# Kernel tuning notes

Hardware: AMD Instinct MI355X
Metric: run time of the kernel (lower is better)

Reference implementation:

```python
"""Interleaved hybrid trunk for a diffusion / flow-matching generator over latent tokens.

Layer i uses token mixer (i mod 3): 0 = grouped-query attention with per-head q/k RMSNorm and
2-D axial rotary positions (context keys in the same softmax), 1 = multi-scale centred pooling
mixer (PoolFormer style), 2 = chunked spatial-gating MLP (gMLP style). Every layer is followed by a
gated ConvFFN (centred depthwise conv, width 3). adaLN-style modulation (shift/scale/gate) from
SiLU(c) for latent tokens and from SiLU(c_ctx) for context tokens, which use the same weights and
form an un-noised prefix read by the latent tokens.

Inputs:  x (BATCH, SEQ, D_MODEL), c (BATCH, D_MODEL), ctx (BATCH, CTX_LEN, D_MODEL), c_ctx (D_MODEL,)
         plus per-layer weights.
Output:  (BATCH, SEQ, D_MODEL) latent stream after the final RMSNorm.
"""
import jax, jax.numpy as jnp
from jax import lax

D_MODEL = 1024
BATCH = 4
SEQ = 4096
DEPTH = 4

GRID_W = 64
CTX_LEN = 256
N_MIXERS = 3
EPS = 1e-6
N_MOD = 6
N_HEADS = 16
HEAD_DIM = D_MODEL // N_HEADS
N_KV_HEADS = 4
Q_GROUP = N_HEADS // N_KV_HEADS
Q_BLOCK = 128
ROPE_THETA = 10000.0
POOL_WINDOWS = (2, 4, 8, 16)
N_POOL_GROUPS = len(POOL_WINDOWS)
POOL_GROUP_DIM = D_MODEL // N_POOL_GROUPS
SGU_CHUNK = 128
SGU_WIDTH = D_MODEL
SGU_GROUPS = 8
SGU_GROUP_DIM = SGU_WIDTH // SGU_GROUPS
FFN_HIDDEN = 2816
CONV_WIDTH = 3


def rmsnorm(x, g):
    xf = x.astype(jnp.float32)
    y = xf * lax.rsqrt(jnp.mean(xf * xf, axis=-1, keepdims=True) + EPS)
    return (y * g.astype(jnp.float32)).astype(x.dtype)


def modulation(vec, w, b):
    mod = (jax.nn.silu(vec) @ w + b)[:, None, :]
    return jnp.split(mod, N_MOD, axis=-1)


def modulate(h, shift, scale):
    return h * (1 + scale) + shift


def axial_tables(length, dtype):
    rows = length // GRID_W
    row = jnp.repeat(jnp.arange(rows), GRID_W).astype(jnp.float32)
    col = jnp.tile(jnp.arange(GRID_W), rows).astype(jnp.float32)
    n_freq = HEAD_DIM // 4
    freqs = ROPE_THETA ** (-jnp.arange(n_freq, dtype=jnp.float32) / n_freq)
    ang_r = row[:, None] * freqs
    ang_c = col[:, None] * freqs
    tab = lambda a: (jnp.cos(a)[None, :, None, :].astype(dtype), jnp.sin(a)[None, :, None, :].astype(dtype))
    return tab(ang_r), tab(ang_c)


def _rotate(u, cos, sin):
    n = u.shape[-1] // 2
    u1, u2 = u[..., :n], u[..., n:]
    return jnp.concatenate([u1 * cos - u2 * sin, u2 * cos + u1 * sin], axis=-1)


def rope_2d(x, tables):
    (cr, sr), (cc, sc) = tables
    half = HEAD_DIM // 2
    return jnp.concatenate([_rotate(x[..., :half], cr, sr), _rotate(x[..., half:], cc, sc)], axis=-1)


def attend(q, k, v):
    s = jnp.einsum('bqkgd,bskd->bkgqs', q, k).astype(jnp.float32) * (HEAD_DIM ** -0.5)
    p = jax.nn.softmax(s, axis=-1).astype(v.dtype)
    return jnp.einsum('bkgqs,bskd->bqkgd', p, v)


def attention_mixer(hx, hc, wqkv, q_gain, k_gain, wo, need_ctx):
    B, L, _ = hx.shape
    Lc = hc.shape[1]
    nq, nk = N_HEADS * HEAD_DIM, N_KV_HEADS * HEAD_DIM

    def project(h):
        qkv = h @ wqkv
        n = h.shape[1]
        q = qkv[..., :nq].reshape(B, n, N_HEADS, HEAD_DIM)
        k = qkv[..., nq:nq + nk].reshape(B, n, N_KV_HEADS, HEAD_DIM)
        v = qkv[..., nq + nk:].reshape(B, n, N_KV_HEADS, HEAD_DIM)
        return rmsnorm(q, q_gain), rmsnorm(k, k_gain), v

    qx, kx, vx = project(hx)
    qc, kc, vc = project(hc)
    tables = axial_tables(L, hx.dtype)
    qx, kx = rope_2d(qx, tables), rope_2d(kx, tables)

    k_all = jnp.concatenate([kc, kx], axis=1)
    v_all = jnp.concatenate([vc, vx], axis=1)
    nb = L // Q_BLOCK
    qb = qx.reshape(B, nb, Q_BLOCK, N_KV_HEADS, Q_GROUP, HEAD_DIM).transpose(1, 0, 2, 3, 4, 5)
    ob = lax.map(lambda q: attend(q, k_all, v_all), qb)
    ox = ob.transpose(1, 0, 2, 3, 4, 5).reshape(B, L, nq) @ wo
    if not need_ctx:
        return ox, None
    oc = attend(qc.reshape(B, Lc, N_KV_HEADS, Q_GROUP, HEAD_DIM), kc, vc).reshape(B, Lc, nq) @ wo
    return ox, oc


def pool_mixer(h, w, b, scale):
    B, L, C = h.shape
    cs = jnp.cumsum(h.astype(jnp.float32), axis=1)
    cs = jnp.concatenate([jnp.zeros((B, 1, C), jnp.float32), cs], axis=1)
    t = jnp.arange(L)
    outs = []
    for g, win in enumerate(POOL_WINDOWS):
        lo = jnp.maximum(t - win // 2, 0)
        hi = jnp.minimum(t + win - win // 2 - 1, L - 1)
        sl = cs[..., g * POOL_GROUP_DIM:(g + 1) * POOL_GROUP_DIM]
        s = jnp.take(sl, hi + 1, axis=1) - jnp.take(sl, lo, axis=1)
        cnt = (hi - lo + 1).astype(jnp.float32)[None, :, None]
        outs.append(s / cnt)
    pooled = jnp.concatenate(outs, axis=-1).astype(h.dtype) - h
    y = jnp.einsum('blgd,gde->blge', pooled.reshape(B, L, N_POOL_GROUPS, POOL_GROUP_DIM), w).reshape(B, L, C) + b
    return y * scale


def sgu_mixer(h, w_in, v_gain, w_s, b_s, w_out):
    B, L, _ = h.shape
    z = jax.nn.gelu(h @ w_in)
    u, v = z[..., :SGU_WIDTH], z[..., SGU_WIDTH:]
    v = rmsnorm(v, v_gain)
    nc = L // SGU_CHUNK
    vv = v.reshape(B, nc, SGU_CHUNK, SGU_GROUPS, SGU_GROUP_DIM)
    y = jnp.einsum('gmn,bcnge->bcmge', w_s, vv) + b_s.T[None, None, :, :, None]
    return (u * y.reshape(B, L, SGU_WIDTH)) @ w_out


def dwconv(a, w, b):
    L = a.shape[1]
    p = CONV_WIDTH // 2
    ap = jnp.pad(a, ((0, 0), (p, CONV_WIDTH - 1 - p), (0, 0)))
    return sum(ap[:, k:k + L] * w[k] for k in range(CONV_WIDTH)) + b


def conv_ffn(h, w_up, conv_w, conv_b, w_down):
    a = dwconv(h @ w_up, conv_w, conv_b)
    val, gate = a[..., :FFN_HIDDEN], a[..., FFN_HIDDEN:]
    return (jax.nn.silu(gate) * val) @ w_down


def setup_inputs(seed: int = 0) -> dict:
    key = jax.random.key(seed)
    ks = iter(jax.random.split(key, 32))
    D, F = D_MODEL, FFN_HIDDEN
    n_a = len(range(0, DEPTH, N_MIXERS))
    n_b = len(range(1, DEPTH, N_MIXERS))
    n_c = len(range(2, DEPTH, N_MIXERS))
    nrm = lambda shape, s: jax.random.normal(next(ks), shape, jnp.float32) * s
    gain = lambda shape: 1.0 + nrm(shape, 0.02)
    qkv_w = (N_HEADS + 2 * N_KV_HEADS) * HEAD_DIM
    return {
        "x": nrm((BATCH, SEQ, D), 1.0),
        "c": nrm((BATCH, D), 1.0),
        "ctx": nrm((BATCH, CTX_LEN, D), 1.0),
        "c_ctx": nrm((D,), 1.0),
        "ada_w": nrm((DEPTH, D, N_MOD * D), 0.5 * D ** -0.5),
        "ada_b": nrm((DEPTH, N_MOD * D), 0.02),
        "norm_w": gain((DEPTH, 2, D)),
        "attn_wqkv": nrm((n_a, D, qkv_w), D ** -0.5),
        "attn_q_gain": gain((n_a, HEAD_DIM)),
        "attn_k_gain": gain((n_a, HEAD_DIM)),
        "attn_wo": nrm((n_a, N_HEADS * HEAD_DIM, D), (N_HEADS * HEAD_DIM) ** -0.5),
        "pool_w": nrm((n_b, N_POOL_GROUPS, POOL_GROUP_DIM, POOL_GROUP_DIM), POOL_GROUP_DIM ** -0.5),
        "pool_b": nrm((n_b, D), 0.02),
        "pool_scale": 1.0 + nrm((n_b, D), 0.1),
        "sgu_w_in": nrm((n_c, D, 2 * SGU_WIDTH), D ** -0.5),
        "sgu_v_gain": gain((n_c, SGU_WIDTH)),
        "sgu_w_s": nrm((n_c, SGU_GROUPS, SGU_CHUNK, SGU_CHUNK), SGU_CHUNK ** -0.5),
        "sgu_b_s": 1.0 + nrm((n_c, SGU_GROUPS, SGU_CHUNK), 0.1),
        "sgu_w_out": nrm((n_c, SGU_WIDTH, D), SGU_WIDTH ** -0.5),
        "ffn_w_up": nrm((DEPTH, D, 2 * F), D ** -0.5),
        "ffn_conv_w": nrm((DEPTH, CONV_WIDTH, 2 * F), CONV_WIDTH ** -0.5),
        "ffn_conv_b": nrm((DEPTH, 2 * F), 0.02),
        "ffn_w_down": nrm((DEPTH, F, D), F ** -0.5),
        "final_norm": gain((D,)),
    }


def reference(x, c, ctx, c_ctx, ada_w, ada_b, norm_w, attn_wqkv, attn_q_gain, attn_k_gain, attn_wo,
              pool_w, pool_b, pool_scale, sgu_w_in, sgu_v_gain, sgu_w_s, sgu_b_s, sgu_w_out,
              ffn_w_up, ffn_conv_w, ffn_conv_b, ffn_w_down, final_norm):
    xc = ctx
    c_vec = c_ctx[None, :]
    for i in range(DEPTH):
        kind, j, last = i % N_MIXERS, i // N_MIXERS, i == DEPTH - 1
        sh1, sc1, g1, sh2, sc2, g2 = modulation(c, ada_w[i], ada_b[i])
        csh1, csc1, cg1, csh2, csc2, cg2 = modulation(c_vec, ada_w[i], ada_b[i])
        hx = modulate(rmsnorm(x, norm_w[i, 0]), sh1, sc1)
        hc = modulate(rmsnorm(xc, norm_w[i, 0]), csh1, csc1)
        if kind == 0:
            dx, dc = attention_mixer(hx, hc, attn_wqkv[j], attn_q_gain[j], attn_k_gain[j], attn_wo[j],
                                     need_ctx=not last)
        elif kind == 1:
            dx = pool_mixer(hx, pool_w[j], pool_b[j], pool_scale[j])
            dc = None if last else pool_mixer(hc, pool_w[j], pool_b[j], pool_scale[j])
        else:
            dx = sgu_mixer(hx, sgu_w_in[j], sgu_v_gain[j], sgu_w_s[j], sgu_b_s[j], sgu_w_out[j])
            dc = None if last else sgu_mixer(hc, sgu_w_in[j], sgu_v_gain[j], sgu_w_s[j], sgu_b_s[j], sgu_w_out[j])
        x = x + g1 * dx
        hx2 = modulate(rmsnorm(x, norm_w[i, 1]), sh2, sc2)
        x = x + g2 * conv_ffn(hx2, ffn_w_up[i], ffn_conv_w[i], ffn_conv_b[i], ffn_w_down[i])
        if not last:
            xc = xc + cg1 * dc
            hc2 = modulate(rmsnorm(xc, norm_w[i, 1]), csh2, csc2)
            xc = xc + cg2 * conv_ffn(hc2, ffn_w_up[i], ffn_conv_w[i], ffn_conv_b[i], ffn_w_down[i])
    return rmsnorm(x, final_norm)
```

## Files before the change

### kernel.hip

```cpp
#include <hip/hip_runtime.h>
#include <hip/hip_cooperative_groups.h>
#include <cstdio>
#include <cstdint>
namespace cg = cooperative_groups;

constexpr int D = 1024, NB = 4, L = 4096, LC = 256, DEPTH = 4;
constexpr int NLAT = NB * L, NCTX = NB * LC, NTOK = NLAT + NCTX;
constexpr int FF = 2816, FF2 = 5632;
constexpr int NH = 16, HD = 64, NKV = 4, QKVW = 1536;
constexpr float EPS = 1e-6f;
constexpr int NT = 512;
constexpr int NWAVES = 8;
constexpr int RP = 1152;
constexpr int RPP = 288;

#define LAS __attribute__((address_space(3)))
typedef unsigned short bf16_t;
typedef short bf16x8 __attribute__((ext_vector_type(8)));
typedef float f32x4 __attribute__((ext_vector_type(4)));
typedef unsigned u32x4 __attribute__((ext_vector_type(4)));
typedef unsigned u32x2 __attribute__((ext_vector_type(2)));

__device__ __forceinline__ unsigned f2bf(float f) { unsigned u = __builtin_bit_cast(unsigned, f); return (u + 0x7fffu + ((u >> 16) & 1u)) >> 16; }
typedef float f32x2_c __attribute__((ext_vector_type(2))); typedef __bf16 bf16x2_c __attribute__((ext_vector_type(2)));
__device__ __forceinline__ unsigned pk2(float lo, float hi) { f32x2_c v = {lo, hi}; bf16x2_c b = __builtin_convertvector(v, bf16x2_c); return __builtin_bit_cast(unsigned, b); }
typedef _Float16 h16x2_c __attribute__((ext_vector_type(2)));
__device__ __forceinline__ unsigned pkh2(float lo, float hi) { unsigned a, b; asm("v_cvt_f16_f32 %0, %1" : "=v"(a) : "v"(lo)); asm("v_cvt_f16_f32 %0, %1" : "=v"(b) : "v"(hi));
    return (a & 0xffffu) | (b << 16); }
__device__ __forceinline__ f32x4 unpkh4(u32x2 w) {
    float a, b, c, d; const unsigned hx = w.x >> 16, hy = w.y >> 16;
    asm("v_cvt_f32_f16 %0, %1" : "=v"(a) : "v"(w.x)); asm("v_cvt_f32_f16 %0, %1" : "=v"(b) : "v"(hx));
    asm("v_cvt_f32_f16 %0, %1" : "=v"(c) : "v"(w.y)); asm("v_cvt_f32_f16 %0, %1" : "=v"(d) : "v"(hy));
    return (f32x4){a, b, c, d};
}
__device__ __forceinline__ float bf2f(unsigned short b) { return __builtin_bit_cast(float, (unsigned)b << 16); }

namespace pg8 {
constexpr int BM = 256, BK = 64, HALF = 128, HTB = HALF * BK * 2, STAGE_BYTES = 8 * HTB, NXCD = 8, WGM = 8;
__host__ __device__ __forceinline__ int lds_byte(int r, int c) { const int st = (r >> 4) * 2 + (c >> 5), rr = r & 15, cc = c & 31, ob = rr * 64 + cc * 2; return st * 1024 + (ob ^ (((ob >> 9) & 1) << 5)); }
__host__ __device__ __forceinline__ void stage_rc(int b, int& R, int& C) { const int st = b / 1024, sb = b % 1024, swz = sb ^ (((sb >> 9) & 1) << 5); R = (st >> 1) * 16 + swz / 64; C = (st & 1) * 32 + (swz % 64) / 2; }

struct Unit { int pm, pn; int kt0, nkt  ; int rng  ; int role  ; };
struct Gemm { const bf16_t* A; const bf16_t* Bt; int lda, ldb, K; size_t a_pn_step, b_unit_step, b_half_step; };

struct StaticOrder {
    int nM, nN, nwg, G, c;
    __host__ __device__ __forceinline__ void init(int M, int N, int G_, int c_) { nM = M / BM; nN = N / BM; nwg = nM * nN; G = G_; c = c_; }
    __host__ __device__ __forceinline__ bool next(int i, Unit& u) const {
        const long Lx = (long)i * G + c; if (Lx >= nwg) return false;
        int wgid = (int)Lx; { const int q = nwg / NXCD, r = nwg % NXCD, xcd = wgid % NXCD, off = wgid / NXCD; wgid = (xcd < r ? xcd * (q + 1) : r * (q + 1) + (xcd - r) * q) + off; }
        const int nig = WGM * nN, gid = wgid / nig, fm = gid * WGM, gsz = (nM - fm) < WGM ? (nM - fm) : WGM;
        u.pm = fm + ((wgid % nig) % gsz); u.pn = (wgid % nig) / gsz; u.kt0 = 0; u.nkt = 0; u.rng = 0; u.role = 0; return true;
    }
};


struct StreamOrder {
    int nN, nkt, nblk, r, s, e;
    int mode;
    __host__ __device__ __forceinline__ void init(int M, int N, int K, int G, int c, int mode_) { mode = mode_; const int nM = M / BM; nN = N / BM; nkt = K / BK; nblk = nM * nN / 16;
        const int x = c % 8, i = c / 8; r = (G == 256) ? (2 * x + (i & 1)) + 16 * (i >> 1) : c;
        const long q = (long)nM * nN * nkt / 4; s = 4 * (int)((long)r * q / G); e = 4 * (int)((long)(r + 1) * q / G); }
    __host__ __device__ __forceinline__ bool next(int i, Unit& u) const {
        const bool has_tail = (s % nkt) != 0;
        if (mode == 0) { if (i > 0 || !has_tail) return false; } else if (has_tail) ++i;
        int p = s; for (int k = 0; k < i; ++k) { const int ue = (p / nkt + 1) * nkt; p = ue < e ? ue : e; }
        if (p >= e) return false;
        const int ui = p / nkt, kt0 = p % nkt, ue = (ui + 1) * nkt, pe = ue < e ? ue : e;
        const int k = ui / nblk, j = ui % nblk, ncb = nN / 4, jb = j / ncb, jc = j % ncb;
        u.pm = 4 * jb + (k & 3); u.pn = 4 * jc + (k >> 2); u.kt0 = kt0; u.nkt = pe - p; u.rng = r; u.role = (kt0 == 0 && pe == ue) ? 0 : (kt0 > 0 ? 1 : 2);
        return true;
    }
};

template <class Epi, class Sched, bool ALIGN_EPI>
__device__ __forceinline__ void gemm_phase(LAS unsigned char* lds, const Gemm g, const Sched& S, const Epi& E) {
    int tid = threadIdx.x; asm volatile("" : "+v"(tid));
    const int wid = __builtin_amdgcn_readfirstlane(tid >> 6), lane = tid & 63, wr = wid >> 2, wc = wid & 3, fr = lane & 15, fq = lane >> 4;
    int K = g.K; asm volatile("" : "+s"(K));
    const int nt_full = K / BK;
    unsigned voffA[2], voffB[2];
#pragma unroll
    for (int i = 0; i < 2; ++i) { int R, C; stage_rc(tid * 16 + i * 8192, R, C); const int Rb = Epi::brow(R);
        voffA[i] = (unsigned)(R * g.lda + C) * 2u; voffB[i] = (unsigned)(Rb * g.ldb + C) * 2u; }
    const size_t kstep = (size_t)(BK * 2);
    const size_t hstepA = (size_t)HALF * g.lda * 2, tstepA = 2 * hstepA, hstepB = g.b_half_step;
    const unsigned ldsw = (unsigned)wid * 1024u;
    const int aoff = lds_byte(wr * 64 + fr, fq * 8), boff = lds_byte(wc * 32 + fr, fq * 8);
#define PG8_SA(b, h) (((b) * 2 + (h)) * HTB)
#define PG8_SB(b, h) ((4 + (b) * 2 + (h)) * HTB)
#define PG8_STAGE(bufoff, gbase, voff) do { _Pragma("unroll") for (int _i = 0; _i < 2; ++_i) \
        __builtin_amdgcn_global_load_lds((const unsigned*)((const char*)(gbase) + (voff)[_i]), (LAS unsigned*)(lds + (bufoff) + ldsw + _i * 8192), 16, 0, 0); } while (0)
#define PG8_LDA(dst, b, h) do { _Pragma("unroll") for (int m = 0; m < 4; ++m) _Pragma("unroll") for (int k = 0; k < 2; ++k) dst[m][k] = *(const LAS bf16x8*)(lds + PG8_SA(b, h) + aoff + m * 2048 + k * 1024); } while (0)
#define PG8_LDB(dst, b, h) do { _Pragma("unroll") for (int n = 0; n < 2; ++n) _Pragma("unroll") for (int k = 0; k < 2; ++k) dst[n][k] = *(const LAS bf16x8*)(lds + PG8_SB(b, h) + boff + n * 2048 + k * 1024); } while (0)
#define PG8_MMA(ai, bj, At, Bt) do { __builtin_amdgcn_s_setprio(1); _Pragma("unroll") for (int m = 0; m < 4; ++m) _Pragma("unroll") for (int n = 0; n < 2; ++n) _Pragma("unroll") for (int k = 0; k < 2; ++k) \
        acc[ai][bj][m][n] = __builtin_amdgcn_mfma_f32_16x16x32_bf16(Bt[n][k], At[m][k], acc[ai][bj][m][n], 0, 0, 0); __builtin_amdgcn_s_setprio(0); } while (0)
#define PG8_WAIT_V(n) asm volatile("s_waitcnt vmcnt(" #n ")" ::: "memory")
#define PG8_WAIT_L(n) asm volatile("s_waitcnt lgkmcnt(" #n ")" ::: "memory")
#define PG8_BAR __builtin_amdgcn_s_barrier()
#define PG8_SCHED __builtin_amdgcn_sched_barrier(0)
    Unit cur, nxt; int ui = 0;
    if (!S.next(0, cur)) return;
    f32x4 acc[2][2][4][2];
#pragma unroll
    for (int a = 0; a < 2; ++a)
#pragma unroll
        for (int b = 0; b < 2; ++b)
#pragma unroll
            for (int m = 0; m < 4; ++m)
#pragma unroll
                for (int n = 0; n < 2; ++n) acc[a][b][m][n] = (f32x4){0.f, 0.f, 0.f, 0.f};
    bf16x8 At[4][2], B0[2][2], B1[2][2];
    const char* cA = (const char*)g.A + (size_t)cur.pm * tstepA + (size_t)cur.pn * g.a_pn_step + (size_t)cur.kt0 * kstep; const char* cB = (const char*)g.Bt + (size_t)cur.pn * g.b_unit_step + (size_t)cur.kt0 * kstep;
    int nt = cur.nkt ? cur.nkt : nt_full;
    { int l2 = threadIdx.x; asm volatile("" : "+v"(l2)); l2 &= 63; E.prefetch(cur, wid, l2, 0); }
    PG8_STAGE(PG8_SB(0, 0), cB, voffB); PG8_STAGE(PG8_SB(0, 1), cB + hstepB, voffB); PG8_STAGE(PG8_SA(0, 0), cA, voffA); PG8_STAGE(PG8_SA(0, 1), cA + hstepA, voffA);
    if (wr == 1) PG8_BAR;
    PG8_WAIT_V(2); PG8_BAR;
    PG8_STAGE(PG8_SB(1, 0), cB + kstep, voffB); PG8_STAGE(PG8_SA(1, 0), cA + kstep, voffA); PG8_STAGE(PG8_SB(1, 1), cB + hstepB + kstep, voffB);
    PG8_WAIT_V(6); PG8_BAR;
    for (;;) {
        const bool has_next = S.next(ui + 1, nxt);
        const char* nA = has_next ? (const char*)g.A + (size_t)nxt.pm * tstepA + (size_t)nxt.pn * g.a_pn_step + (size_t)nxt.kt0 * kstep : cA; const char* nB = has_next ? (const char*)g.Bt + (size_t)nxt.pn * g.b_unit_step + (size_t)nxt.kt0 * kstep : cB;
        for (int t = 0; t < nt; t += 2) {
            const bool last = (t == nt - 2);
            const char* a1 = cA + (size_t)(t + 1) * kstep;
            const char* a2 = last ? nA : cA + (size_t)(t + 2) * kstep; const char* b2 = last ? nB : cB + (size_t)(t + 2) * kstep;
            const char* a3 = a2 + kstep; const char* b3 = b2 + kstep;
            PG8_LDB(B0, 0, 0); PG8_LDB(B1, 0, 1); PG8_SCHED; PG8_LDA(At, 0, 0); PG8_STAGE(PG8_SA(1, 1), a1 + hstepA, voffA);
            PG8_WAIT_V(8); PG8_WAIT_L(0); PG8_BAR; PG8_MMA(0, 0, At, B0); PG8_MMA(0, 1, At, B1); PG8_BAR; PG8_SCHED;
            PG8_LDA(At, 0, 1); PG8_STAGE(PG8_SB(0, 0), b2, voffB); PG8_STAGE(PG8_SB(0, 1), b2 + hstepB, voffB); PG8_STAGE(PG8_SA(0, 0), a2, voffA);
            PG8_WAIT_V(8); PG8_WAIT_L(0); PG8_BAR; PG8_MMA(1, 0, At, B0); PG8_MMA(1, 1, At, B1); PG8_BAR; PG8_SCHED;
            PG8_LDB(B0, 1, 0); PG8_LDB(B1, 1, 1); PG8_SCHED; PG8_LDA(At, 1, 0); PG8_STAGE(PG8_SA(0, 1), a2 + hstepA, voffA);
            PG8_WAIT_V(8); PG8_WAIT_L(0); PG8_BAR; PG8_MMA(0, 0, At, B0); PG8_MMA(0, 1, At, B1); PG8_BAR; PG8_SCHED;
            PG8_LDA(At, 1, 1); PG8_STAGE(PG8_SB(1, 0), b3, voffB); PG8_STAGE(PG8_SB(1, 1), b3 + hstepB, voffB); PG8_STAGE(PG8_SA(1, 0), a3, voffA);
            PG8_WAIT_V(8); PG8_WAIT_L(0); PG8_BAR; PG8_MMA(1, 0, At, B0); PG8_MMA(1, 1, At, B1); PG8_BAR; PG8_SCHED;
        }
        if constexpr (ALIGN_EPI) { if (wr == 0) PG8_BAR; }
        { int t2 = threadIdx.x; asm volatile("" : "+v"(t2));
          const int wid2 = __builtin_amdgcn_readfirstlane(t2 >> 6), lane2 = t2 & 63; E(acc, cur, wid2 >> 2, wid2 & 3, lane2 & 15, lane2 >> 4, ui & 1); }
        if (!has_next) break;
#pragma unroll
        for (int a = 0; a < 2; ++a)
#pragma unroll
            for (int b = 0; b < 2; ++b)
#pragma unroll
                for (int m = 0; m < 4; ++m)
#pragma unroll
                    for (int n = 0; n < 2; ++n) acc[a][b][m][n] = (f32x4){0.f, 0.f, 0.f, 0.f};
        cur = nxt; cA = nA; cB = nB; ++ui; nt = cur.nkt ? cur.nkt : nt_full;
        { int l2 = threadIdx.x; asm volatile("" : "+v"(l2)); l2 &= 63; E.prefetch(cur, wid, l2, ui & 1); }
        if constexpr (ALIGN_EPI) { if (wr == 1) PG8_BAR; }
    }
    PG8_WAIT_V(0);
    if constexpr (!ALIGN_EPI) { if (wr == 0) PG8_BAR; }
    PG8_BAR;
#undef PG8_SA
#undef PG8_SB
#undef PG8_STAGE
#undef PG8_LDA
#undef PG8_LDB
#undef PG8_MMA
#undef PG8_WAIT_V
#undef PG8_WAIT_L
#undef PG8_BAR
#undef PG8_SCHED
}
}

namespace attn_body {
using s16x4 = __attribute__((ext_vector_type(4))) short;
using f32x16 = __attribute__((ext_vector_type(16))) float;
constexpr int DM = RP, KP = 256, NW = 8, QBLK = 32, QB = 256, KVBLK = 64;
__device__ __forceinline__ int crow(int r, int hi) { return (r & 3) + 8 * (r >> 2) + 4 * hi; }
#define SBAR() __builtin_amdgcn_sched_barrier(0)
constexpr int NSLOT = 3, SLOTB = 8192;
constexpr int LDS_K = 0, LDS_V = NSLOT * SLOTB, LDS_WS = 2 * NSLOT * SLOTB, LDS_OST = LDS_WS + NW * 64 * 4, LDS_QST = LDS_OST + NW * 4096, LDS_BYTES_A = LDS_QST + NW * 4096;
constexpr float C2 = 0.125f * 1.4426950408889634f;
__device__ __forceinline__ void glds16(const void* gsrc, unsigned lds_dst) { unsigned keep;
    asm volatile("s_mov_b32 %0, m0\n\ts_mov_b32 m0, %2\n\ts_nop 0\n\tglobal_load_lds_dwordx4 %1, off\n\ts_mov_b32 m0, %0" : "=&s"(keep) : "v"(gsrc), "s"(lds_dst) : "memory"); }
typedef float f32x2_t __attribute__((ext_vector_type(2))); typedef __bf16 bf16x2_t __attribute__((ext_vector_type(2)));
__device__ __forceinline__ unsigned cvtpk_s(float lo, float hi) { f32x2_t v = {lo, hi}; bf16x2_t b = __builtin_convertvector(v, bf16x2_t); return __builtin_bit_cast(unsigned, b); }
#define WAIT_BAR(N) asm volatile("s_waitcnt vmcnt(" #N ") lgkmcnt(0)\n\ts_barrier" ::: "memory")
__device__ __forceinline__ void qkt(f32x16& p0, f32x16& p1, const char* Kslot, const bf16x8* qr, const f32x16& negm, int r32, int hi) {
    const int kb0 = r32 * 128 + ((hi ^ ((r32 >> 1) & 7)) * 16);
#pragma unroll
    for (int d0 = 0; d0 < 4; ++d0) {
        const bf16x8 b0 = *reinterpret_cast<const bf16x8*>(Kslot + (kb0 ^ (32 * d0)));
        const bf16x8 b1 = *reinterpret_cast<const bf16x8*>(Kslot + (kb0 ^ (32 * d0)) + 4096);
        if (d0 == 0) { p0 = __builtin_amdgcn_mfma_f32_32x32x16_bf16(b0, qr[0], negm, 0, 0, 0); p1 = __builtin_amdgcn_mfma_f32_32x32x16_bf16(b1, qr[0], negm, 0, 0, 0); }
        else { p0 = __builtin_amdgcn_mfma_f32_32x32x16_bf16(b0, qr[d0], p0, 0, 0, 0); p1 = __builtin_amdgcn_mfma_f32_32x32x16_bf16(b1, qr[d0], p1, 0, 0, 0); } }
}
typedef __attribute__((address_space(3))) const char* lds_cptr;
typedef short v4i16_t __attribute__((ext_vector_type(4)));
#define KLD(p) (*(const __attribute__((address_space(3))) bf16x8*)(p))
__device__ __forceinline__ void kload2(bf16x8* kf, lds_cptr kbase, int kb0, int slot, int j) { const lds_cptr kp = kbase + ((kb0 ^ (32 * j)) + slot); kf[2 * j] = KLD(kp); kf[2 * j + 1] = KLD(kp + 4096); }
__device__ __forceinline__ void kload8(bf16x8* kf, lds_cptr kbase, int kb0, int slot) { kload2(kf, kbase, kb0, slot, 0); kload2(kf, kbase, kb0, slot, 1); kload2(kf, kbase, kb0, slot, 2); kload2(kf, kbase, kb0, slot, 3); }
__device__ __forceinline__ s16x4 vtr(lds_cptr p) { return __builtin_bit_cast(s16x4, __builtin_amdgcn_ds_read_tr16_b64_v4i16((__attribute__((address_space(3))) v4i16_t*)p)); }
__device__ __forceinline__ void pv(f32x16* o, int vb, bf16x8 pa0, bf16x8 pa1, bf16x8 pa2, bf16x8 pa3) {
#pragma unroll
    for (int d0 = 0; d0 < 2; ++d0) { s16x4 lo[4], hi[4];
#pragma unroll
        for (int ks = 0; ks < 4; ++ks) {
            asm volatile("ds_read_b64_tr_b16 %0,%1 offset:%c2" : "=&v"(lo[ks]) : "v"(vb), "i"(d0 * 4096 + ks * 1024) : "memory");
            asm volatile("ds_read_b64_tr_b16 %0,%1 offset:%c2" : "=&v"(hi[ks]) : "v"(vb), "i"(d0 * 4096 + ks * 1024 + 512) : "memory"); }
        asm volatile("s_waitcnt lgkmcnt(0)" ::: "memory"); SBAR();
#define PK(k) (bf16x8){lo[k][0], lo[k][1], lo[k][2], lo[k][3], hi[k][0], hi[k][1], hi[k][2], hi[k][3]}
        o[d0] = __builtin_amdgcn_mfma_f32_32x32x16_bf16(pa0, PK(0), o[d0], 0, 0, 0);
        o[d0] = __builtin_amdgcn_mfma_f32_32x32x16_bf16(pa1, PK(1), o[d0], 0, 0, 0);
        o[d0] = __builtin_amdgcn_mfma_f32_32x32x16_bf16(pa2, PK(2), o[d0], 0, 0, 0);
        o[d0] = __builtin_amdgcn_mfma_f32_32x32x16_bf16(pa3, PK(3), o[d0], 0, 0, 0);
#undef PK
    }
}
__device__ __forceinline__ void attn_unit(int qrow0, int h, int nh, int krow0, int kvh, int NT, float m2, bf16_t* Q, const bf16_t* __restrict__ K, const bf16_t* __restrict__ V, char* shm) {
    int tid = threadIdx.x; asm volatile("" : "+v"(tid));
    const int lane = tid & 63, r32 = lane & 31, hi = lane >> 5; const int wid = __builtin_amdgcn_readfirstlane(tid >> 6);
    const bf16_t* Qw = Q + (size_t)(qrow0 + wid * QBLK) * DM + h * 64;
    const bf16_t* Kh = K + (size_t)krow0 * KP + kvh * 64; const bf16_t* Vh = V + (size_t)krow0 * KP + kvh * 64;
    const unsigned lds0 = (unsigned)(uintptr_t)shm;
    float* wsf = (float*)(shm + LDS_WS) + wid * 64;
    const int kkey = 8 * wid + (lane >> 3);
    const bf16_t* ksrc = Kh + (long)kkey * KP + (((lane & 7) ^ ((kkey >> 1) & 7)) * 8);
    const bf16_t* vsrc = Vh + (long)(16 * (wid & 3) + (lane >> 2)) * KP + (wid >> 2) * 32 + (lane & 3) * 8;
    const unsigned kdst = lds0 + LDS_K + wid * 1024, vdst = lds0 + LDS_V + wid * 1024;
#define DMA_K(t, slot) glds16(ksrc + (long)(t) * KVBLK * KP, (unsigned)__builtin_amdgcn_readfirstlane(kdst + (slot)))
#define DMA_V(t, slot) glds16(vsrc + (long)(t) * KVBLK * KP, (unsigned)__builtin_amdgcn_readfirstlane(vdst + (slot)))
    const int TT = nh * NT; int kt3 = 4 % NT, vt1 = 2 % NT;
    const unsigned qst = lds0 + LDS_QST + wid * 4096;
#define DMA_Q(hh) do { const bf16_t* qn_ = Q + (size_t)(qrow0 + wid * QBLK) * DM + (hh) * 64 + (long)r32 * DM + hi * 8; _Pragma("unroll") for (int d0 = 0; d0 < 4; ++d0) glds16(qn_ + d0 * 16, (unsigned)__builtin_amdgcn_readfirstlane(qst + d0 * 1024)); } while (0)
    const int vb0 = (int)(lds0 + LDS_V) + ((lane >> 4) & 1) * 32 + (lane & 3) * 8 + (4 * hi + ((lane & 15) >> 2)) * 64;
    const char* Kbase = shm + LDS_K; bf16x8 kf[8];
    const lds_cptr shm3 = (lds_cptr)shm; const lds_cptr kbase = shm3 + LDS_K; const int kb0 = r32 * 128 + ((hi ^ ((r32 >> 1) & 7)) * 16); const lds_cptr vp0 = shm3 + LDS_V + ((lane >> 4) & 1) * 32 + (lane & 3) * 8 + (4 * hi + ((lane & 15) >> 2)) * 64;
    DMA_K(0, 0); DMA_V(0, 0); DMA_K(1, SLOTB);
    bf16x8 qr[4];
#pragma unroll
    for (int d0 = 0; d0 < 4; ++d0) qr[d0] = *reinterpret_cast<const bf16x8*>(&Qw[(long)r32 * DM + d0 * 16 + hi * 8]);
    float l_reg = 0.f; f32x16 o[2]; o[0] = f32x16{}; o[1] = f32x16{}; f32x16 negm;
#pragma unroll
    for (int r = 0; r < 16; ++r) negm[r] = -m2;
    asm volatile("" : "+v"(negm));
    f32x16 pA0, pA1, pB0, pB1;
    int sl_prev = 0, sl_cur = 0, sl_next = SLOTB;
#define ROT() do { sl_prev = sl_cur; sl_cur = sl_next; sl_next = (sl_next == (NSLOT - 1) * SLOTB) ? 0 : sl_next + SLOTB; } while (0)
    if (nh > 1) DMA_Q(h + 1);
    DMA_K(2, 2 * SLOTB);
    WAIT_BAR(3);
    qkt(pA0, pA1, Kbase, qr, negm, r32, hi);
#pragma unroll
    for (int r = 0; r < 16; ++r) { pA0[r] = __builtin_amdgcn_exp2f(pA0[r]); pA1[r] = __builtin_amdgcn_exp2f(pA1[r]); }
    WAIT_BAR(0);
    DMA_K(3, 0); DMA_V(1, SLOTB);
    ROT();
    kload8(kf, kbase, kb0, sl_cur);
    WAIT_BAR(2);
    s16x4 vlo[8], vhi[8]; u32x4 pw0, pw1, pw2, pw3;
#define PKW(P, B) cvtpk_s(P[B], P[B + 1])
#define PAF(k) __builtin_bit_cast(bf16x8, pw##k)
#define VFR(i) (bf16x8){vlo[i][0], vlo[i][1], vlo[i][2], vlo[i][3], vhi[i][0], vhi[i][1], vhi[i][2], vhi[i][3]}
#define PIN(x) asm volatile("" : "+v"(x))
#define GAPA(MF, A0, A1, A2, A3, W0, W1, PW) do { MF; sacc += A0; sacc += A1; sacc += A2; sacc += A3; PIN(sacc); W0; W1; PIN(PW); SBAR(); } while (0)
#define EX(v) __builtin_amdgcn_exp2f(v)
#define GAPB(MF, X, B) do { MF; X[B] = EX(X[B]); X[B + 1] = EX(X[B + 1]); X[B + 2] = EX(X[B + 2]); X[B + 3] = EX(X[B + 3]); PIN(X); SBAR(); } while (0)
#define VRD(i) do { vlo[i] = vtr(vp_ + (((i) >> 2) * 4096 + ((i) & 3) * 1024)); vhi[i] = vtr(vp_ + (((i) >> 2) * 4096 + ((i) & 3) * 1024 + 512)); } while (0)
#define KRD(G, j) do { if (G) { kload2(kf, kbase, kb0, sl_next, j); SBAR(); } } while (0)
#define MF32(a, b, c) __builtin_amdgcn_mfma_f32_32x32x16_bf16(a, b, c, 0, 0, 0)
#define STEP(C0, C1, P0, P1, t, GK, GV, GL) do { SBAR(); \
    const lds_cptr vp_ = vp0 + sl_prev; \
    VRD(0); SBAR(); float sacc = (P0[0] + P0[1]); \
    GAPA(C0 = MF32(kf[0], qr[0], negm), P0[2], P0[3], P0[4], P0[5],     pw0[0] = PKW(P0, 0), pw0[1] = PKW(P0, 2), pw0); \
    VRD(4); SBAR(); GAPA(C1 = MF32(kf[1], qr[0], negm), P0[6], P0[7], P0[8], P0[9],     pw0[2] = PKW(P0, 4), pw0[3] = PKW(P0, 6), pw0); \
    VRD(1); SBAR(); GAPA(C0 = MF32(kf[2], qr[1], C0),   P0[10], P0[11], P0[12], P0[13], pw1[0] = PKW(P0, 8), pw1[1] = PKW(P0, 10), pw1); \
    VRD(5); SBAR(); GAPA(C1 = MF32(kf[3], qr[1], C1),   P0[14], P0[15], P1[0], P1[1],   pw1[2] = PKW(P0, 12), pw1[3] = PKW(P0, 14), pw1); \
    VRD(2); SBAR(); GAPA(C0 = MF32(kf[4], qr[2], C0),   P1[2], P1[3], P1[4], P1[5],     pw2[0] = PKW(P1, 0), pw2[1] = PKW(P1, 2), pw2); \
    VRD(6); SBAR(); GAPA(C1 = MF32(kf[5], qr[2], C1),   P1[6], P1[7], P1[8], P1[9],     pw2[2] = PKW(P1, 4), pw2[3] = PKW(P1, 6), pw2); \
    VRD(3); SBAR(); GAPA(C0 = MF32(kf[6], qr[3], C0),   P1[10], P1[11], P1[12], P1[13], pw3[0] = PKW(P1, 8), pw3[1] = PKW(P1, 10), pw3); \
    VRD(7); SBAR(); GAPA(C1 = MF32(kf[7], qr[3], C1),   P1[14], P1[15], 0.f, 0.f,       pw3[2] = PKW(P1, 12), pw3[3] = PKW(P1, 14), pw3); \
    l_reg += sacc; \
    if (GK) { DMA_K(kt3, sl_cur); } if (GV) { DMA_V(vt1, sl_next); } kt3 = (kt3 + 1 == NT) ? 0 : kt3 + 1; vt1 = (vt1 + 1 == NT) ? 0 : vt1 + 1; \
    SBAR(); \
    GAPB(o[0] = MF32(PAF(0), VFR(0), o[0]), C0, 0); \
    GAPB(o[1] = MF32(PAF(0), VFR(4), o[1]), C0, 4); \
    KRD(GL, 0); GAPB(o[0] = MF32(PAF(1), VFR(1), o[0]), C0, 8); \
    KRD(GL, 1); GAPB(o[1] = MF32(PAF(1), VFR(5), o[1]), C0, 12); \
    KRD(GL, 2); GAPB(o[0] = MF32(PAF(2), VFR(2), o[0]), C1, 0); \
    KRD(GL, 3); GAPB(o[1] = MF32(PAF(2), VFR(6), o[1]), C1, 4); \
    GAPB(o[0] = MF32(PAF(3), VFR(3), o[0]), C1, 8); \
    GAPB(o[1] = MF32(PAF(3), VFR(7), o[1]), C1, 12); \
    } while (0)
#define FINALIZE(hh) do { \
    { auto rr = __builtin_amdgcn_permlane32_swap(__float_as_uint(l_reg), __float_as_uint(l_reg), false, false); l_reg = __uint_as_float(rr[0]) + __uint_as_float(rr[1]); } \
    if (hi == 0) wsf[32 + r32] = l_reg; asm volatile("s_waitcnt lgkmcnt(0)" ::: "memory"); \
    float rli[16]; \
    _Pragma("unroll") for (int r = 0; r < 16; ++r) rli[r] = __builtin_amdgcn_rcpf(wsf[32 + crow(r, hi)]); \
    bf16_t* Ow = Q + (size_t)(qrow0 + wid * QBLK) * DM + (hh) * 64; \
    { bf16_t* stg = (bf16_t*)(shm + LDS_OST) + wid * 2048; \
      _Pragma("unroll") for (int r = 0; r < 16; ++r) { const int orow = crow(r, hi); \
          _Pragma("unroll") for (int d0 = 0; d0 < 2; ++d0) stg[orow * 64 + d0 * 32 + r32] = (bf16_t)f2bf(o[d0][r] * rli[r]); } \
      asm volatile("s_waitcnt lgkmcnt(0)" ::: "memory"); \
      _Pragma("unroll") for (int i = 0; i < 4; ++i) { const int row = i * 8 + (lane >> 3), ch = lane & 7; const u32x4 v = *(const u32x4*)(stg + row * 64 + ch * 8); *(u32x4*)(Ow + (long)row * DM + ch * 8) = v; } \
      asm volatile("s_waitcnt lgkmcnt(0)" ::: "memory"); } } while (0)
    int t = 1, hcur = h;
    for (int m = 0; m < nh; ++m) {
        const bool lasth = (m == nh - 1); const int lim = lasth ? TT - 5 : (m + 1) * NT - 1;
        for (; t < lim; t += 2) {
            STEP(pB0, pB1, pA0, pA1, t, true, true, true);     WAIT_BAR(2); ROT();
            STEP(pA0, pA1, pB0, pB1, t + 1, true, true, true); WAIT_BAR(2); ROT();
        }
        if (!lasth) {
            STEP(pB0, pB1, pA0, pA1, t, true, true, true);     WAIT_BAR(2); ROT();
#pragma unroll
            for (int d0 = 0; d0 < 4; ++d0) qr[d0] = *(const __attribute__((address_space(3))) bf16x8*)((lds_cptr)shm3 + LDS_QST + wid * 4096 + d0 * 1024 + lane * 16);
            STEP(pA0, pA1, pB0, pB1, t + 1, true, true, true); WAIT_BAR(2); ROT();
            FINALIZE(hcur);
            o[0] = f32x16{}; o[1] = f32x16{}; l_reg = 0.f;
            ++hcur; t += 2;
            if (hcur + 1 < h + nh) DMA_Q(hcur + 1);
        }
    }
#define ENDW(tt) do { if ((tt) + 3 < TT) { WAIT_BAR(2); } else if ((tt) + 2 < TT) { WAIT_BAR(1); } else { WAIT_BAR(0); } } while (0)
    for (; t + 1 < TT; t += 2) {
        STEP(pB0, pB1, pA0, pA1, t, (t + 3 < TT), (t + 1 < TT), (t + 1 < TT));         ENDW(t);     ROT();
        STEP(pA0, pA1, pB0, pB1, t + 1, (t + 4 < TT), (t + 2 < TT), (t + 2 < TT));     ENDW(t + 1); ROT();
    }
    STEP(pB0, pB1, pA0, pA1, TT - 1, false, false, false);
    { float sacc = pB0[0] + pB0[1];
#pragma unroll
      for (int r = 2; r < 16; ++r) sacc += pB0[r];
#pragma unroll
      for (int r = 0; r < 16; ++r) sacc += pB1[r];
      l_reg += sacc;
      pw0 = (u32x4){PKW(pB0, 0), PKW(pB0, 2), PKW(pB0, 4), PKW(pB0, 6)}; pw1 = (u32x4){PKW(pB0, 8), PKW(pB0, 10), PKW(pB0, 12), PKW(pB0, 14)}; pw2 = (u32x4){PKW(pB1, 0), PKW(pB1, 2), PKW(pB1, 4), PKW(pB1, 6)}; pw3 = (u32x4){PKW(pB1, 8), PKW(pB1, 10), PKW(pB1, 12), PKW(pB1, 14)};
      SBAR(); pv(o, vb0 + sl_cur, PAF(0), PAF(1), PAF(2), PAF(3)); }
#undef PKW
#undef PAF
#undef VFR
#undef PIN
#undef GAPA
#undef GAPB
#undef EX
#undef VRD
#undef KRD
#undef STEP
#undef ENDW
#undef MF32
    FINALIZE(hcur);
    asm volatile("s_waitcnt lgkmcnt(0)\n\ts_barrier" ::: "memory");
#undef FINALIZE
#undef DMA_K
#undef DMA_V
#undef ROT
}
#undef SBAR
#undef WAIT_BAR
}

constexpr size_t MiB = 1u << 20;
constexpr size_t WS_CTL = 0, CTL_ZERO_BYTES = 640 * 1024;
constexpr size_t WS_SFLAG = 64 * 1024, SFLAG_PHASE = 272 * 256, WS_ZERO = 32 * 1024  ;
constexpr size_t WS_MOD = 1 * MiB;
constexpr size_t WS_ROPE = 1 * MiB + 512 * 1024;
constexpr size_t WS_WQKV = 2 * MiB;
constexpr size_t WS_WO = 9 * MiB;
constexpr size_t WS_WPOOL = 14 * MiB;
constexpr size_t WS_WIN = 15 * MiB;
constexpr size_t WS_WOUT = 20 * MiB;
constexpr size_t WS_WUP = 23 * MiB;
constexpr size_t WS_WDN = 73 * MiB;
constexpr size_t WS_H = 95 * MiB;
constexpr size_t WS_BIG1 = 134 * MiB;
constexpr size_t WS_BIG2 = 230 * MiB;
constexpr size_t WS_PARTX = 302 * MiB;
constexpr size_t WS_BIASW = 303 * MiB;
constexpr size_t BW_QKV = 0, BW_WIN = 2 * 5 * 1536, BW_UP = BW_WIN + 5 * 2048;
constexpr size_t BW_CONVP = BW_UP + 4 * 5 * 5632  , BW_GAINP = BW_CONVP + 4 * 22 * 1024  , BW_END = BW_GAINP + 512;
static_assert(BW_END * 4 <= MiB, "BIASW region");
constexpr size_t WS_XB = 304 * MiB;
constexpr size_t WS_END = 343 * MiB;
constexpr size_t WS_SU = WS_BIG1, WS_SV = WS_BIG1 + 40 * MiB, WS_SPART = WS_BIG1 + 80 * MiB;
constexpr size_t WS_EDGE = WS_BIG2 + 60 * MiB;
constexpr size_t WS_Q = WS_BIG2, WS_K = WS_BIG2 + 40 * MiB, WS_V = WS_K + 10 * MiB;
static_assert((size_t)NTOK * FF * 2 <= 96 * MiB && (size_t)NTOK * RP * 2 <= 40 * MiB && WS_XB + (size_t)NTOK * RP * 2 <= WS_END && WS_H + (size_t)NTOK * RP * 2 <= WS_BIG1 && WS_WUP + (size_t)4 * FF2 * RP * 2 <= WS_WDN, "ws map");

constexpr int RING_BYTES = 131072, LDSCTL_OFF = RING_BYTES, MISC_OFF = LDSCTL_OFF + 320, XB_OFF = LDSCTL_OFF + 1024  ,
              PRM_OFF = XB_OFF + 12288  , PRM_STRIDE = 9728,
              ROPE_OFF = XB_OFF + 2048  , LDS_BYTES = PRM_OFF + 2 * PRM_STRIDE;
static_assert(LDS_BYTES <= 163840, "LDS");

#define XB_TMO      128
#define XB_XCNT(j)  (256  + 64 * (j))
#define XB_XSUB(j)  (1280 + 64 * (j))
#define XB_XGEN(j)  (2304 + 64 * (j))
#define XB_TOP      3328
#define XB_TOPGEN   3392
#define XCD_BAR_WORDS 3456
#define XB_SPIN_CAP (1u << 18)
__device__ __forceinline__ unsigned xb_ld(unsigned* p)              { return __hip_atomic_load(p, __ATOMIC_RELAXED, __HIP_MEMORY_SCOPE_AGENT); }
__device__ __forceinline__ unsigned xb_add(unsigned* p, unsigned v) { return __hip_atomic_fetch_add(p, v, __ATOMIC_RELAXED, __HIP_MEMORY_SCOPE_AGENT); }
__device__ __forceinline__ unsigned xb_xcc_id() { return (unsigned)__builtin_amdgcn_s_getreg((3 << 11) | 20) & 0xFu; }
#define XB_SPIN(cond, bar) do { unsigned _sp = 0; while (cond) { __builtin_amdgcn_s_sleep(1); \
    if ((++_sp & 255u) == 0u) { if (xb_ld(&(bar)[XB_TMO])) break; if (_sp > XB_SPIN_CAP) { atomicAdd(&(bar)[XB_TMO], 1u); break; } } } } while (0)
struct XcdBarrier { unsigned* bar; unsigned x; volatile LAS unsigned* st; };
__device__ __forceinline__ XcdBarrier xcd_barrier_post(unsigned* bar, volatile LAS unsigned* st) {
    XcdBarrier b; b.bar = bar; b.x = xb_xcc_id(); b.st = st;
    if (threadIdx.x == 0) (void)xb_add(&bar[XB_XCNT(b.x)], 1u);
    return b;
}
__device__ __forceinline__ void xcd_barrier_complete(unsigned* bar, unsigned x, unsigned& nloc, unsigned& nx) {
    const unsigned G = gridDim.x * gridDim.y * gridDim.z;
    unsigned sum, cnt, mine, sp = 0u;
    for (;;) {
        sum = 0u; cnt = 0u; mine = 0u;
#pragma unroll
        for (unsigned j = 0; j < 16; ++j) { const unsigned c = xb_ld(&bar[XB_XCNT(j)]); sum += c; cnt += (c > 0u) ? 1u : 0u; mine = (j == x) ? c : mine; }
        if (sum == G) break;
        __builtin_amdgcn_s_sleep(1);
        if ((++sp & 255u) == 0u) { if (xb_ld(&bar[XB_TMO])) break; if (sp > XB_SPIN_CAP) { atomicAdd(&bar[XB_TMO], 1u); break; } }
    }
    nloc = mine > 0u ? mine : 1u; nx = cnt > 0u ? cnt : 1u;
}
__device__ __forceinline__ void xcd_barrier(const XcdBarrier& b) {
    asm volatile("s_waitcnt vmcnt(0)" ::: "memory");
    __syncthreads();
    if (threadIdx.x == 0) {
        unsigned long long bar_u = (unsigned long long)b.bar; unsigned blo = __builtin_amdgcn_readfirstlane((unsigned)bar_u), bhi = __builtin_amdgcn_readfirstlane((unsigned)(bar_u >> 32));
        asm volatile("" : "+s"(blo), "+s"(bhi)); unsigned* bar = (unsigned*)(((unsigned long long)bhi << 32) | blo); unsigned bx = __builtin_amdgcn_readfirstlane(b.x); asm volatile("" : "+s"(bx));
        __builtin_amdgcn_s_waitcnt(0);
        unsigned nloc = b.st[0], nx = b.st[1];
        if (nloc == 0u) { xcd_barrier_complete(bar, bx, nloc, nx); b.st[0] = nloc; b.st[1] = nx; }
        const unsigned old = xb_add(&bar[XB_XSUB(bx)], 1u);
        const unsigned gen = old / nloc;
        if (old + 1u == (gen + 1u) * nloc) {
            __builtin_amdgcn_fence(__ATOMIC_RELEASE, "agent");
            asm volatile("s_waitcnt vmcnt(0)" ::: "memory");
            const unsigned og = xb_add(&bar[XB_TOP], 1u);
            const unsigned tg = og / nx;
            if (og + 1u == (tg + 1u) * nx) {
#pragma unroll
                for (unsigned j = 0; j < 16; ++j) (void)xb_add(&bar[XB_XGEN(j)], 1u);
                (void)xb_add(&bar[XB_TOPGEN], 1u);
            } else XB_SPIN(xb_ld(&bar[XB_TOPGEN]) <= tg, bar);
            __builtin_amdgcn_fence(__ATOMIC_ACQUIRE, "agent");
            asm volatile("s_waitcnt vmcnt(0)" ::: "memory");
        } else {
            XB_SPIN(xb_ld(&bar[XB_XGEN(bx)]) <= gen, bar);
            __builtin_amdgcn_fence(__ATOMIC_ACQUIRE, "agent");
            asm volatile("s_waitcnt vmcnt(0)" ::: "memory");
        }
    }
    __syncthreads();
}

struct Params { const float* in[24]; float* out; unsigned char* ws; };
enum { I_X = 0, I_C, I_CTX, I_CCTX, I_ADAW, I_ADAB, I_NORMW, I_WQKV, I_QG, I_KG, I_WO, I_POOLW, I_POOLB, I_POOLS, I_SWIN, I_SVG, I_SWS, I_SBS, I_SWOUT, I_WUP, I_CONVW, I_CONVB, I_WDN, I_FNORM };

struct Frame {
    unsigned char* ws; float* X;
    LAS unsigned char* lds3;
    float* lds;
};
__device__ __forceinline__ const float* inp(const Params& p, int k) { asm volatile("" : "+s"(k)); return p.in[k]; }
#define IN(k) inp(p, (k))
#define PHASE_IDS int tid = threadIdx.x; asm volatile("" : "+v"(tid)); const int lane = tid & 63, wave = __builtin_amdgcn_readfirstlane(tid >> 6); int bid = blockIdx.x; asm volatile("" : "+s"(bid)); const int G = gridDim.x; (void)lane; (void)wave; (void)bid; (void)G;
__device__ __forceinline__ unsigned char* wsp(unsigned char* ws, unsigned off) { asm volatile("" : "+s"(off)); return ws + off; }
#define WSP(T, off) ((T*)wsp(F.ws, (unsigned)(off)))

__device__ __forceinline__ float wave_sum(float v) {
#pragma unroll
    for (int o = 32; o > 0; o >>= 1) v += __shfl_xor(v, o);
    return v;
}
__device__ __forceinline__ int vidx(int r) { return r < NLAT ? r / L : 4; }
__device__ __forceinline__ float silu_f(float x) { return x / (1.f + expf(-x)); }


__device__ __forceinline__ void dma1k(const void* src, LAS unsigned char* dst, int lane) {
    __builtin_amdgcn_global_load_lds((const unsigned*)((const char*)src + lane * 16), (LAS unsigned*)dst, 16, 0, 0);
}
__device__ __forceinline__ void epi_sync() { asm volatile("s_waitcnt vmcnt(0) lgkmcnt(0)" ::: "memory"); __builtin_amdgcn_s_barrier(); asm volatile("" ::: "memory"); }
__device__ __forceinline__ void row_rs(const LAS float* prm, int rl_base, float (&rs)[2][4]) {
#pragma unroll
    for (int ai = 0; ai < 2; ++ai)
#pragma unroll
        for (int m = 0; m < 4; ++m) { const f32x4 q = *(const LAS f32x4*)(prm + (rl_base + ai * 128 + m * 16) * 4); rs[ai][m] = rsqrtf(((q[0] + q[1]) + (q[2] + q[3])) * (1.f / D) + EPS); }
}
template <bool POOL, bool FINM = false>
struct EpiResid {
    static __host__ __device__ __forceinline__ int brow(int R) { const int rho = R & 31, n = rho >> 4, i = rho & 15; return (R & ~31) + 8 * (i >> 2) + 4 * n + (i & 3); }
    bf16_t* X  ; const float* mod_layer; int part; const float* bias; const float* scale;
    bf16_t* Hn; float* PARTX; const float* nwn; const float* modn; int partn; LAS float* sred  ; LAS float* prm;
    static constexpr int FIN_TAG = 99;
    __device__ __forceinline__ void prefetch(const pg8::Unit& u, int wid, int lane, int pbuf) const {
        const int rt = u.pm * 256, v = rt >= NLAT ? 4 : rt / L; const unsigned c = u.pn * 256; LAS unsigned char* pb = (LAS unsigned char*)prm + pbuf * PRM_STRIDE;
        if (wid == 0) dma1k(mod_layer + ((size_t)v * 6 + part) * D + c, pb, lane);
        if (Hn != nullptr) { if (wid == 1) dma1k(nwn + c, pb + 1024, lane); if (wid == 2) dma1k(modn + ((size_t)v * 6 + partn) * D + c, pb + 2048, lane); }
        if (POOL) { if (wid == 3) dma1k(scale + c, pb + 3072, lane); if (wid == 4) dma1k(bias + c, pb + 4096, lane); }
    }
    __device__ __forceinline__ void operator()(const f32x4 (&acc)[2][2][4][2], const pg8::Unit& u, int wr, int wc, int fr, int fq, int pbuf) const {
        const LAS float* prm = this->prm + pbuf * (PRM_STRIDE / 4);
        const int rt = u.pm * 256; const bool isctx = rt >= NLAT; const int v = isctx ? 4 : rt / L;
        const bf16_t* src = X + (size_t)rt * RP; bf16_t* dst = X + (size_t)rt * RP;
        const int tid = (wr * 4 + wc) * 64 + fq * 16 + fr;
        const bool next = Hn != nullptr, fin = FINM && !next && partn == FIN_TAG, need_ss = next || fin;
        const int colu = wc * 32 + 8 * fq, col0 = u.pn * 256 + colu;
#define RES_LOAD(XV, g_) do { const int c_ = col0 + ((g_) >> 1) * 128; _Pragma("unroll") for (int m = 0; m < 4; ++m) \
            XV[m] = *(const u32x4*)(src + (unsigned)((wr * 64 + fr + ((g_) & 1) * 128 + m * 16) * RP + c_)); } while (0)
        u32x4 xA[4], xB[4];
        RES_LOAD(xA, 0); RES_LOAD(xB, 1);
        float ss[2][4];
#pragma unroll
        for (int ai = 0; ai < 2; ++ai)
#pragma unroll
            for (int m = 0; m < 4; ++m) ss[ai][m] = 0.f;
#define RES_PROC(XV, g_) do { constexpr int bj_ = (g_) >> 1, ai = (g_) & 1; const int cu = colu + bj_ * 128, c = col0 + bj_ * 128; \
            f32x4 gv0 = *(const LAS f32x4*)(prm + cu), gv1 = *(const LAS f32x4*)(prm + cu + 4), ga0, ga1, gn0, gn1; \
            if (POOL) { gv0 = gv0 * *(const LAS f32x4*)(prm + 768 + cu); gv1 = gv1 * *(const LAS f32x4*)(prm + 768 + cu + 4); ga0 = gv0 * *(const LAS f32x4*)(prm + 1024 + cu); ga1 = gv1 * *(const LAS f32x4*)(prm + 1024 + cu + 4); } \
            if (next) { gn0 = *(const LAS f32x4*)(prm + 256 + cu) * (*(const LAS f32x4*)(prm + 512 + cu) + 1.f); gn1 = *(const LAS f32x4*)(prm + 256 + cu + 4) * (*(const LAS f32x4*)(prm + 512 + cu + 4) + 1.f); } \
            _Pragma("unroll") for (int m = 0; m < 4; ++m) { const int rl = wr * 64 + fr + ai * 128 + m * 16; const unsigned off = (unsigned)rl * RP + c; \
                const u32x4 xw_ = XV[m]; const f32x4 xo0 = unpkh4((u32x2){xw_.x, xw_.y}), xo1 = unpkh4((u32x2){xw_.z, xw_.w}); \
                f32x4 xn0 = xo0 + gv0 * acc[ai][bj_][m][0], xn1 = xo1 + gv1 * acc[ai][bj_][m][1]; if (POOL) { xn0 = xn0 + ga0; xn1 = xn1 + ga1; } \
                { u32x4 xw; xw.x = pkh2(xn0[0], xn0[1]); xw.y = pkh2(xn0[2], xn0[3]); xw.z = pkh2(xn1[0], xn1[1]); xw.w = pkh2(xn1[2], xn1[3]); *(u32x4*)(dst + off) = xw; } \
                if (need_ss) ss[ai][m] += ((xn0[0] * xn0[0] + xn0[1] * xn0[1]) + (xn0[2] * xn0[2] + xn0[3] * xn0[3])) + ((xn1[0] * xn1[0] + xn1[1] * xn1[1]) + (xn1[2] * xn1[2] + xn1[3] * xn1[3])); \
                if (next) { const f32x4 hv0 = xn0 * gn0, hv1 = xn1 * gn1; \
                    u32x4 w; w.x = pk2(hv0[0], hv0[1]); w.y = pk2(hv0[2], hv0[3]); w.z = pk2(hv1[0], hv1[1]); w.w = pk2(hv1[2], hv1[3]); *(u32x4*)(Hn + (unsigned)(rt + rl) * RP + c) = w; } } } while (0)
        RES_PROC(xA, 0); asm volatile("" ::: "memory");
        RES_LOAD(xA, 2); asm volatile("" ::: "memory");
        RES_PROC(xB, 1); asm volatile("" ::: "memory");
        RES_LOAD(xB, 3); asm volatile("" ::: "memory");
        RES_PROC(xA, 2); asm volatile("" ::: "memory");
        RES_PROC(xB, 3);
#undef RES_LOAD
#undef RES_PROC
        if (need_ss) {
#pragma unroll
            for (int ai = 0; ai < 2; ++ai)
#pragma unroll
                for (int m = 0; m < 4; ++m) { float t = ss[ai][m]; t += __shfl_xor(t, 16); t += __shfl_xor(t, 32);
                    if (fq == 0) sred[(wr * 64 + fr + ai * 128 + m * 16) * 4 + wc] = t; }
            asm volatile("s_waitcnt lgkmcnt(0)" ::: "memory"); __builtin_amdgcn_s_barrier(); asm volatile("" ::: "memory");
            if (tid < 256) { const f32x4 q = *(const LAS f32x4*)(sred + tid * 4); const float t = (q[0] + q[1]) + (q[2] + q[3]);
                if (!fin) PARTX[(unsigned)(rt + tid) * 4u + u.pn] = t;
                else { const __amdgpu_buffer_rsrc_t prs = __builtin_amdgcn_make_buffer_rsrc((void*)PARTX, 0, 0x7fffffff, 0x00020000);
                       __builtin_amdgcn_raw_buffer_store_b32(__builtin_bit_cast(unsigned, t), prs, ((unsigned)(rt + tid) * 4u + u.pn) * 4u, 0, 16  ); } }
        }
    }
};


template <class Epi> struct EpiTailT {
    static __host__ __device__ __forceinline__ int brow(int R) { return Epi::brow(R); }
    __device__ __forceinline__ void prefetch(const pg8::Unit&, int, int, int) const {}
    float* slab; unsigned* flags;
    __device__ __forceinline__ void operator()(const f32x4 (&acc)[2][2][4][2], const pg8::Unit& u, int wr, int wc, int fr, int fq, int pbuf) const {
        const int tid = (wr * 4 + wc) * 64 + fq * 16 + fr; const unsigned ui = u.rng;
        const __amdgpu_buffer_rsrc_t rsrc = __builtin_amdgcn_make_buffer_rsrc((void*)slab, 0, 0x7fffffff, 0x00020000);
        const unsigned voff = ui * 131072u + (unsigned)tid * 16u;
#pragma unroll
        for (int ai = 0; ai < 2; ++ai)
#pragma unroll
            for (int bj = 0; bj < 2; ++bj)
#pragma unroll
                for (int m = 0; m < 4; ++m) { const f32x4 a = acc[ai][bj][m][0], b = acc[ai][bj][m][1];
                    u32x4 w; w.x = pkh2(a[0], a[1]); w.y = pkh2(a[2], a[3]); w.z = pkh2(b[0], b[1]); w.w = pkh2(b[2], b[3]);
                    __builtin_amdgcn_raw_buffer_store_b128(w, rsrc, voff, ((ai * 2 + bj) * 4 + m) * 8192, 16  ); }
        asm volatile("s_waitcnt vmcnt(0)" ::: "memory"); __builtin_amdgcn_s_barrier(); asm volatile("" ::: "memory");
        if (tid == 0) __hip_atomic_store(flags + ui * 64, 1u, __ATOMIC_RELAXED, __HIP_MEMORY_SCOPE_AGENT);
    }
};
template <class Epi> struct EpiHead {
    static __host__ __device__ __forceinline__ int brow(int R) { return Epi::brow(R); }
    __device__ __forceinline__ void prefetch(const pg8::Unit& u, int wid, int lane, int pbuf) const { E.prefetch(u, wid, lane, pbuf); }
    Epi E; const float* slab; unsigned* flags; LAS unsigned char* lds3  ;
    __device__ __forceinline__ void operator()(f32x4 (&acc)[2][2][4][2], const pg8::Unit& u, int wr, int wc, int fr, int fq, int pbuf) const {
        const int tid = (wr * 4 + wc) * 64 + fq * 16 + fr; const unsigned ui = u.rng + 1;
        const bool head = u.role == 2;
        if (head) {
            if (tid == 0) { unsigned sp = 0;
                while (__hip_atomic_load(flags + ui * 64, __ATOMIC_RELAXED, __HIP_MEMORY_SCOPE_AGENT) == 0u) { __builtin_amdgcn_s_sleep(2); if (++sp > (1u << 22)) break; }
                __builtin_amdgcn_fence(__ATOMIC_ACQUIRE, "agent"); asm volatile("s_waitcnt vmcnt(0)" ::: "memory"); }
            asm volatile("s_waitcnt vmcnt(0) lgkmcnt(0)" ::: "memory"); __builtin_amdgcn_s_barrier(); asm volatile("" ::: "memory");
            const int w8 = wr * 4 + wc; const char* sp = (const char*)slab + (size_t)ui * 131072u + w8 * 1024;
#pragma unroll
            for (int g = 0; g < 16; ++g) dma1k(sp + g * 8192, lds3 + g * 8192 + w8 * 1024, (fq << 4) | fr);
            asm volatile("s_waitcnt vmcnt(0)" ::: "memory");
        }
        const unsigned lbase = head ? (unsigned)tid * 16u : (unsigned)XB_OFF; const int gmul = head ? 8192 : 0;
#pragma unroll
        for (int ai = 0; ai < 2; ++ai)
#pragma unroll
            for (int bj = 0; bj < 2; ++bj)
#pragma unroll
                for (int m = 0; m < 4; ++m) { const u32x4 t = *(const LAS u32x4*)(lds3 + lbase + ((ai * 2 + bj) * 4 + m) * gmul);
                    u32x2 lo, hi; lo.x = t.x; lo.y = t.y; hi.x = t.z; hi.y = t.w;
                    acc[ai][bj][m][0] = acc[ai][bj][m][0] + unpkh4(lo); acc[ai][bj][m][1] = acc[ai][bj][m][1] + unpkh4(hi);
                    asm volatile("" : "+v"(acc[ai][bj][m][0]), "+v"(acc[ai][bj][m][1]) :: "memory"); }
        asm volatile("s_waitcnt lgkmcnt(0)" ::: "memory");
        E(acc, u, wr, wc, fr, fq, pbuf);
    }
};

struct EpiQKV {
    static __host__ __device__ __forceinline__ int brow(int R) { const int wc = R >> 5, n = (R >> 4) & 1, i = R & 15, fq = i >> 2, reg = i & 3; return 64 * wc + 32 * (fq >> 1) + 8 * (fq & 1) + 4 * n + reg; }
    bf16_t* Q; bf16_t* K; size_t kv_stride  ; const float* gainp  ; const float* PARTX; const float* bw  ; LAS float* prm; const LAS float* rope;
    __device__ __forceinline__ void prefetch(const pg8::Unit& u, int wid, int lane, int pbuf) const {
        const int rt = u.pm * 256; LAS unsigned char* pb = (LAS unsigned char*)prm + pbuf * PRM_STRIDE;
        if (wid < 4) dma1k(PARTX + (size_t)rt * 4 + wid * 256, pb + wid * 1024, lane);
        if (wid == 4) dma1k(bw + (size_t)(rt >= NLAT ? 4 : rt / L) * QKVW + u.pn * 256, pb + 4096, lane);
        if (wid == 5) dma1k(gainp, pb + 5120, lane);
    }
    __device__ __forceinline__ void operator()(f32x4 (&acc)[2][2][4][2], const pg8::Unit& u, int wr, int wc, int fr, int fq, int pbuf) const {
        const LAS float* prm = this->prm + pbuf * (PRM_STRIDE / 4);
        const int rt = u.pm * 256; const bool isctx = rt >= NLAT; const int type = u.pn < 4 ? 0 : u.pn - 3;
        const int dimbase = 32 * (fq >> 1) + 8 * (fq & 1);
        const int tid = (wr * 4 + wc) * 64 + fq * 16 + fr;
        { float rsx[2][4]; row_rs(prm, wr * 64 + fr, rsx);
#pragma unroll
          for (int bj = 0; bj < 2; ++bj)
#pragma unroll
              for (int n = 0; n < 2; ++n) { const f32x4 bwv = *(const LAS f32x4*)(prm + 1024 + wc * 64 + dimbase + 16 * bj + 4 * n);
#pragma unroll
                  for (int ai = 0; ai < 2; ++ai)
#pragma unroll
                      for (int m = 0; m < 4; ++m) acc[ai][bj][m][n] = acc[ai][bj][m][n] * rsx[ai][m] + bwv; } }
        const LAS float* gp = prm + (type == 0 ? 1280 : 1344) + dimbase;
        const float osc = type == 0 ? attn_body::C2 : 1.f;
#pragma unroll
        for (int ai = 0; ai < 2; ++ai)
#pragma unroll
            for (int m = 0; m < 4; ++m) {
                const int r = rt + wr * 64 + fr + ai * 128 + m * 16;
                f32x4 y[2][2];
#pragma unroll
                for (int bj = 0; bj < 2; ++bj)
#pragma unroll
                    for (int n = 0; n < 2; ++n) y[bj][n] = acc[ai][bj][m][n];
                if (type < 2) {
                    float ss = 0.f;
#pragma unroll
                    for (int bj = 0; bj < 2; ++bj)
#pragma unroll
                        for (int n = 0; n < 2; ++n) { const f32x4 a = y[bj][n]; ss += (a[0] * a[0] + a[1] * a[1]) + (a[2] * a[2] + a[3] * a[3]); }
                    ss += __shfl_xor(ss, 16); ss += __shfl_xor(ss, 32);
                    const float rs = rsqrtf(ss * (1.f / HD) + EPS) * osc;
#pragma unroll
                    for (int bj = 0; bj < 2; ++bj)
#pragma unroll
                        for (int n = 0; n < 2; ++n) y[bj][n] = y[bj][n] * rs * *(const LAS f32x4*)(gp + 16 * bj + 4 * n);
                    if (!isctx) {
                        const int t = r & (L - 1); const int pos = (fq >> 1) ? (t & 63) : (t >> 6);
#pragma unroll
                        for (int n = 0; n < 2; ++n) {
                            const f32x4 cs = *(const LAS f32x4*)(rope + pos * 16 + 8 * (fq & 1) + 4 * n), sn = *(const LAS f32x4*)(rope + 1024 + pos * 16 + 8 * (fq & 1) + 4 * n);
                            const f32x4 a = y[0][n], b = y[1][n];
                            y[0][n] = a * cs - b * sn; y[1][n] = b * cs + a * sn;
                        }
                    }
                }
                bf16_t* dst;
                if (type == 0) dst = Q + (unsigned)(r * RP + (4 * u.pn + wc) * 64);
                else { const int kvrow = isctx ? ((r - NLAT) >> 8) * (LC + L) + ((r - NLAT) & (LC - 1)) : (r >> 12) * (LC + L) + LC + (r & (L - 1));
                       dst = K + (size_t)(type - 1) * kv_stride + (unsigned)(kvrow * 256 + wc * 64); }
                u32x4 w0, w1;
                w0.x = pk2(y[0][0][0], y[0][0][1]); w0.y = pk2(y[0][0][2], y[0][0][3]); w0.z = pk2(y[0][1][0], y[0][1][1]); w0.w = pk2(y[0][1][2], y[0][1][3]);
                w1.x = pk2(y[1][0][0], y[1][0][1]); w1.y = pk2(y[1][0][2], y[1][0][3]); w1.z = pk2(y[1][1][0], y[1][1][1]); w1.w = pk2(y[1][1][2], y[1][1][3]);
#pragma unroll
                for (int e = 0; e < 4; ++e) { auto sw = __builtin_amdgcn_permlane32_swap(w0[e], w1[e], false, false); w0[e] = sw[0]; w1[e] = sw[1]; }
                *(u32x4*)(dst + 8 * fq) = w0; *(u32x4*)(dst + 32 + 8 * fq) = w1;
            }
    }
};

template <int CTRL> __device__ __forceinline__ float dppf(float oldv, float src) { return __builtin_bit_cast(float, __builtin_amdgcn_update_dpp(__builtin_bit_cast(int, oldv), __builtin_bit_cast(int, src), CTRL, 0xf, 0xf, false)); }
template <int CTRL> __device__ __forceinline__ float dppz(float src) { return __builtin_bit_cast(float, __builtin_amdgcn_update_dpp(0, __builtin_bit_cast(int, src), CTRL, 0xf, 0xf, true)); }
template <int CTRL> __device__ __forceinline__ f32x4 dpp4(f32x4 oldv, f32x4 src) { f32x4 r; r[0] = dppf<CTRL>(oldv[0], src[0]); r[1] = dppf<CTRL>(oldv[1], src[1]); r[2] = dppf<CTRL>(oldv[2], src[2]); r[3] = dppf<CTRL>(oldv[3], src[3]); return r; }
__device__ __forceinline__ float silu_fast(float g) { return g * __builtin_amdgcn_rcpf(1.f + __builtin_amdgcn_exp2f(-1.4426950408889634f * g)); }
__device__ __forceinline__ void conv_in(f32x4& r, const f32x4& x, const f32x4& w0, const f32x4& w2) {
    float r0 = r[0], r1 = r[1], r2 = r[2], r3 = r[3];
    asm volatile("s_nop 1\n\t"
                 "v_fmac_f32_dpp %0, %4, %8 row_shr:1 row_mask:0xf bank_mask:0xf bound_ctrl:0\n\t"
                 "v_fmac_f32_dpp %1, %5, %9 row_shr:1 row_mask:0xf bank_mask:0xf bound_ctrl:0\n\t"
                 "v_fmac_f32_dpp %2, %6, %10 row_shr:1 row_mask:0xf bank_mask:0xf bound_ctrl:0\n\t"
                 "v_fmac_f32_dpp %3, %7, %11 row_shr:1 row_mask:0xf bank_mask:0xf bound_ctrl:0\n\t"
                 "v_fmac_f32_dpp %0, %4, %12 row_shl:1 row_mask:0xf bank_mask:0xf bound_ctrl:0\n\t"
                 "v_fmac_f32_dpp %1, %5, %13 row_shl:1 row_mask:0xf bank_mask:0xf bound_ctrl:0\n\t"
                 "v_fmac_f32_dpp %2, %6, %14 row_shl:1 row_mask:0xf bank_mask:0xf bound_ctrl:0\n\t"
                 "v_fmac_f32_dpp %3, %7, %15 row_shl:1 row_mask:0xf bank_mask:0xf bound_ctrl:0"
                 : "+v"(r0), "+v"(r1), "+v"(r2), "+v"(r3)
                 : "v"(x[0]), "v"(x[1]), "v"(x[2]), "v"(x[3]), "v"(w0[0]), "v"(w0[1]), "v"(w0[2]), "v"(w0[3]), "v"(w2[0]), "v"(w2[1]), "v"(w2[2]), "v"(w2[3]));
    r = (f32x4){r0, r1, r2, r3};
}
template <bool PREV> __device__ __forceinline__ void conv_edge(f32x4& r, const f32x4& x, const f32x4& we) {
    float r0 = r[0], r1 = r[1], r2 = r[2], r3 = r[3];
    if (PREV) asm volatile("s_nop 1\n\t"
                 "v_fmac_f32_dpp %0, %4, %8 row_ror:1 row_mask:0xf bank_mask:0xf\n\t"
                 "v_fmac_f32_dpp %1, %5, %9 row_ror:1 row_mask:0xf bank_mask:0xf\n\t"
                 "v_fmac_f32_dpp %2, %6, %10 row_ror:1 row_mask:0xf bank_mask:0xf\n\t"
                 "v_fmac_f32_dpp %3, %7, %11 row_ror:1 row_mask:0xf bank_mask:0xf"
                 : "+v"(r0), "+v"(r1), "+v"(r2), "+v"(r3) : "v"(x[0]), "v"(x[1]), "v"(x[2]), "v"(x[3]), "v"(we[0]), "v"(we[1]), "v"(we[2]), "v"(we[3]));
    else asm volatile("s_nop 1\n\t"
                 "v_fmac_f32_dpp %0, %4, %8 row_ror:15 row_mask:0xf bank_mask:0xf\n\t"
                 "v_fmac_f32_dpp %1, %5, %9 row_ror:15 row_mask:0xf bank_mask:0xf\n\t"
                 "v_fmac_f32_dpp %2, %6, %10 row_ror:15 row_mask:0xf bank_mask:0xf\n\t"
                 "v_fmac_f32_dpp %3, %7, %11 row_ror:15 row_mask:0xf bank_mask:0xf"
                 : "+v"(r0), "+v"(r1), "+v"(r2), "+v"(r3) : "v"(x[0]), "v"(x[1]), "v"(x[2]), "v"(x[3]), "v"(we[0]), "v"(we[1]), "v"(we[2]), "v"(we[3]));
    r = (f32x4){r0, r1, r2, r3};
}
struct EpiUpConv {
    static __host__ __device__ __forceinline__ int brow(int R) { const int rho = R & 31, n = rho >> 4, i = rho & 15; return (R & ~31) + 8 * (i >> 2) + 4 * n + (i & 3); }
    bf16_t* G; float* EDGE; const float* convp  ; LAS float* xb; const float* PARTX; const float* bwp  ; LAS float* prm;
    __device__ __forceinline__ void prefetch(const pg8::Unit& u, int wid, int lane, int pbuf) const {
        const int rt = u.pm * 256; LAS unsigned char* pb = (LAS unsigned char*)prm + pbuf * PRM_STRIDE;
        if (wid < 4) { dma1k(PARTX + (size_t)rt * 4 + wid * 256, pb + wid * 1024, lane); dma1k(convp + (size_t)u.pn * 1024 + wid * 256, pb + 5120 + wid * 1024, lane); }
        if (wid == 4) dma1k(bwp + ((size_t)(rt >= NLAT ? 4 : rt / L) * 22 + u.pn) * 256, pb + 4096, lane);
    }
    __device__ __forceinline__ void operator()(f32x4 (&acc)[2][2][4][2], const pg8::Unit& u, int wr, int wc, int fr, int fq, int pbuf) const {
        const LAS float* prm = this->prm + pbuf * (PRM_STRIDE / 4);
        constexpr int DPP_SHR1 = 0x111, DPP_SHL1 = 0x101, DPP_ROR1 = 0x121, DPP_ROL1 = 0x12F;
        const int colw = 32 * wc + 8 * fq, f0 = 128 * u.pn, rt = u.pm * 256;
        const int tid = (wr * 4 + wc) * 64 + fq * 16 + fr;
        { float rsx[2][4]; row_rs(prm, wr * 64 + fr, rsx);
#pragma unroll
          for (int bj = 0; bj < 2; ++bj)
#pragma unroll
              for (int n = 0; n < 2; ++n) { const f32x4 bwv = *(const LAS f32x4*)(prm + 1024 + bj * 128 + colw + 4 * n);
#pragma unroll
                  for (int ai = 0; ai < 2; ++ai)
#pragma unroll
                      for (int m = 0; m < 4; ++m) acc[ai][bj][m][n] = acc[ai][bj][m][n] * rsx[ai][m] + bwv; } }
#pragma unroll
        for (int ai = 0; ai < 2; ++ai) { const int q = 2 * ai + wr;
#pragma unroll
            for (int bj = 0; bj < 2; ++bj)
#pragma unroll
                for (int n = 0; n < 2; ++n) {
                    if (fr == 0) *(LAS f32x4*)(xb + (((q + 1) * 2 + 0) * 2 + bj) * 128 + colw + 4 * n) = acc[ai][bj][0][n];
                    if (fr == 15) *(LAS f32x4*)(xb + (((q + 1) * 2 + 1) * 2 + bj) * 128 + colw + 4 * n) = acc[ai][bj][3][n];
                } }
        if (wr == 0 && fr < 2) {
#pragma unroll
            for (int bj = 0; bj < 2; ++bj)
#pragma unroll
                for (int n = 0; n < 2; ++n) *(f32x4*)(EDGE + (unsigned)((u.pm * 4 + fr) * FF2 + bj * FF + f0 + colw + 4 * n)) = acc[0][bj][0][n]; }
        if (wr == 1 && fr >= 14) {
#pragma unroll
            for (int bj = 0; bj < 2; ++bj)
#pragma unroll
                for (int n = 0; n < 2; ++n) *(f32x4*)(EDGE + (unsigned)((u.pm * 4 + (fr - 12)) * FF2 + bj * FF + f0 + colw + 4 * n)) = acc[1][bj][3][n]; }
        asm volatile("s_waitcnt lgkmcnt(0)" ::: "memory"); __builtin_amdgcn_s_barrier(); asm volatile("" ::: "memory");
        const float m0 = fr == 0 ? 1.f : 0.f, m15 = fr == 15 ? 1.f : 0.f;
#pragma unroll
        for (int bj = 0; bj < 2; ++bj)
#pragma unroll
            for (int n = 0; n < 2; ++n) {
                const LAS float* pp = prm + 1024 + bj * 128 + colw + 4 * n;
                const f32x4 w0 = *(const LAS f32x4*)(pp + 256), w1 = *(const LAS f32x4*)(pp + 512), w2 = *(const LAS f32x4*)(pp + 768), bb = *(const LAS f32x4*)(pp + 1024);
                const f32x4 w0e = w0 * m0, w2e = w2 * m15;
#pragma unroll
                for (int ai = 0; ai < 2; ++ai) { const int q = 2 * ai + wr;
                    const f32x4 lo = *(const LAS f32x4*)(xb + ((q * 2 + 1) * 2 + bj) * 128 + colw + 4 * n);
                    const f32x4 hi = *(const LAS f32x4*)(xb + (((q + 2) * 2 + 0) * 2 + bj) * 128 + colw + 4 * n);
                    f32x4 saved = lo;
#pragma unroll
                    for (int m = 0; m < 4; ++m) {
                        const f32x4 cur = acc[ai][bj][m][n];
                        f32x4 r = w1 * cur + bb;
                        if (m == 0) r = r + lo * w0e; else conv_edge<true>(r, saved, w0e);
                        if (m == 3) r = r + hi * w2e; else conv_edge<false>(r, acc[ai][bj][m + 1][n], w2e);
                        conv_in(r, cur, w0, w2);
                        acc[ai][bj][m][n] = r;
                        saved = cur;
                    } }
            }
#pragma unroll
        for (int ai = 0; ai < 2; ++ai)
#pragma unroll
            for (int m = 0; m < 4; ++m) {
                const int r = rt + ai * 128 + wr * 64 + m * 16 + fr;
                float o[8];
#pragma unroll
                for (int n = 0; n < 2; ++n)
#pragma unroll
                    for (int e = 0; e < 4; ++e) { const float gp = acc[ai][1][m][n][e]; o[4 * n + e] = (gp * acc[ai][0][m][n][e]) * __builtin_amdgcn_rcpf(1.f + __builtin_amdgcn_exp2f(gp)); }
                u32x4 w; w.x = pk2(o[0], o[1]); w.y = pk2(o[2], o[3]); w.z = pk2(o[4], o[5]); w.w = pk2(o[6], o[7]);
                *(u32x4*)(G + (unsigned)(r * FF + f0 + colw)) = w;
            }
    }
};
__device__ __forceinline__ void ffn_fixup(const Frame& F, const float* cw, const float* cb, const float* EDGE, bf16_t* Gout) {
    PHASE_IDS
    const int total = 60 * 2 * (FF / 4);
    for (int i = bid * NT + tid; i < total; i += G * NT) {
        const int f = (i % (FF / 4)) * 4, which = (i / (FF / 4)) & 1, bd = i / (2 * (FF / 4));
        const int pmA = (bd / 15) * 16 + bd % 15, pmB = pmA + 1;
        const float* um = which == 0 ? EDGE + ((size_t)pmA * 4 + 2) * FF2 : EDGE + ((size_t)pmA * 4 + 3) * FF2;
        const float* uc = which == 0 ? EDGE + ((size_t)pmA * 4 + 3) * FF2 : EDGE + ((size_t)pmB * 4 + 0) * FF2;
        const float* up = which == 0 ? EDGE + ((size_t)pmB * 4 + 0) * FF2 : EDGE + ((size_t)pmB * 4 + 1) * FF2;
        const int r = pmB * 256 - 1 + which;
        f32x4 a[2];
#pragma unroll
        for (int part = 0; part < 2; ++part) { const int col = part * FF + f;
            a[part] = *(const f32x4*)(cw + col) * *(const f32x4*)(um + col) + *(const f32x4*)(cw + FF2 + col) * *(const f32x4*)(uc + col) + *(const f32x4*)(cw + 2 * FF2 + col) * *(const f32x4*)(up + col) + *(const f32x4*)(cb + col); }
        u32x2 w; w.x = pk2(silu_fast(a[1][0]) * a[0][0], silu_fast(a[1][1]) * a[0][1]); w.y = pk2(silu_fast(a[1][2]) * a[0][2], silu_fast(a[1][3]) * a[0][3]);
        *(u32x2*)(Gout + (size_t)r * FF + f) = w;
    }
}


__device__ __forceinline__ float gelu_fast(float x) { const float u = x * __builtin_fmaf(x * x, -2.885390081777927f * 0.7978845608028654f * 0.044715f, -2.885390081777927f * 0.7978845608028654f); return x * __builtin_amdgcn_rcpf(1.f + __builtin_amdgcn_exp2f(u)); }
struct EpiGelu {
    static __host__ __device__ __forceinline__ int brow(int R) { const int rho = R & 31, n = rho >> 4, i = rho & 15; return (R & ~31) + 8 * (i >> 2) + 4 * n + (i & 3); }
    bf16_t* U; bf16_t* V; float* PART; const float* PARTX; const float* bw  ; LAS float* prm;
    __device__ __forceinline__ void prefetch(const pg8::Unit& u, int wid, int lane, int pbuf) const {
        const int rt = u.pm * 256; LAS unsigned char* pb = (LAS unsigned char*)prm + pbuf * PRM_STRIDE;
        if (wid < 4) dma1k(PARTX + (size_t)rt * 4 + wid * 256, pb + wid * 1024, lane);
        if (wid == 4) dma1k(bw + (size_t)(rt >= NLAT ? 4 : rt / L) * 2048 + u.pn * 256, pb + 4096, lane);
    }
    __device__ __forceinline__ void operator()(f32x4 (&acc)[2][2][4][2], const pg8::Unit& u, int wr, int wc, int fr, int fq, int pbuf) const {
        const LAS float* prm = this->prm + pbuf * (PRM_STRIDE / 4);
        const bool isv = u.pn >= 4; bf16_t* dstb = isv ? V : U; const int colt = (u.pn & 3) * 256 + wc * 32 + 8 * fq;
        const int rt = u.pm * 256, tid = (wr * 4 + wc) * 64 + fq * 16 + fr;
        { float rsx[2][4]; row_rs(prm, wr * 64 + fr, rsx);
#pragma unroll
          for (int bj = 0; bj < 2; ++bj)
#pragma unroll
              for (int n = 0; n < 2; ++n) { const f32x4 bwv = *(const LAS f32x4*)(prm + 1024 + 128 * bj + wc * 32 + 8 * fq + 4 * n);
#pragma unroll
                  for (int ai = 0; ai < 2; ++ai)
#pragma unroll
                      for (int m = 0; m < 4; ++m) acc[ai][bj][m][n] = acc[ai][bj][m][n] * rsx[ai][m] + bwv; } }
#pragma unroll
        for (int ai = 0; ai < 2; ++ai)
#pragma unroll
            for (int m = 0; m < 4; ++m) { const int r = rt + wr * 64 + fr + ai * 128 + m * 16; float ss = 0.f;
#pragma unroll
                for (int bj = 0; bj < 2; ++bj) { float z[8];
#pragma unroll
                    for (int n = 0; n < 2; ++n)
#pragma unroll
                        for (int e = 0; e < 4; ++e) { z[4 * n + e] = gelu_fast(acc[ai][bj][m][n][e]); ss += z[4 * n + e] * z[4 * n + e]; }
                    u32x4 w; w.x = pk2(z[0], z[1]); w.y = pk2(z[2], z[3]); w.z = pk2(z[4], z[5]); w.w = pk2(z[6], z[7]);
                    *(u32x4*)(dstb + (unsigned)(r * RP + colt + bj * 128)) = w; }
                if (isv) { ss += __shfl_xor(ss, 16); ss += __shfl_xor(ss, 32); if (fq == 0) PART[(unsigned)(r * 16 + (u.pn - 4) * 4 + wc)] = ss; }
            }
    }
};
__device__ __forceinline__ void sgu_spatial(const Frame& F, const float* w_s, const float* b_s, const float* vg, const bf16_t* U, const bf16_t* V, const float* PART, bf16_t* Og, int nrows) {
    PHASE_IDS
    typedef short v4i16_t __attribute__((ext_vector_type(4)));
    LAS unsigned char* Vs = F.lds3; LAS float* rsv = (LAS float*)(F.lds3 + 128 * 288);
    const int fr = lane & 15, fq = lane >> 4;
    const int nitems = (nrows / 128) * 8;
    const int m = 16 * wave + fr;
    u32x4 vt[4]; f32x4 pq[4]; f32x4 wa[4][2]; u32x4 uwn[4]; f32x4 gvn[8]; float bsn = 0.f;
#define SGU_LOAD(it_) do { const int ch_ = (it_) >> 3, g_ = (it_) & 7, row0_ = ch_ * 128; \
        _Pragma("unroll") for (int i = 0; i < 4; ++i) { const int e = tid + i * 512, n = e >> 4, c16 = e & 15; vt[i] = *(const u32x4*)(V + (size_t)(row0_ + n) * RP + g_ * 128 + c16 * 8); } \
        if (tid < 128) { _Pragma("unroll") for (int i = 0; i < 4; ++i) pq[i] = *(const f32x4*)(PART + (size_t)(row0_ + tid) * 16 + i * 4); } \
        _Pragma("unroll") for (int ks = 0; ks < 4; ++ks) { const float* wp = w_s + ((size_t)g_ * 128 + m) * 128 + 32 * ks + 8 * fq; wa[ks][0] = *(const f32x4*)wp; wa[ks][1] = *(const f32x4*)(wp + 4); } \
        _Pragma("unroll") for (int cb = 0; cb < 4; ++cb) { const int col = g_ * 128 + 32 * cb + 8 * fq; uwn[cb] = *(const u32x4*)(U + (size_t)(row0_ + m) * RP + col); gvn[2 * cb] = *(const f32x4*)(vg + col); gvn[2 * cb + 1] = *(const f32x4*)(vg + col + 4); } \
        bsn = b_s[g_ * 128 + m]; } while (0)
    if (bid < nitems) SGU_LOAD(bid);
    for (int item = bid; item < nitems; item += G) {
        const int ch = item >> 3, g = item & 7, row0 = ch * 128;
        __syncthreads();
#pragma unroll
        for (int i = 0; i < 4; ++i) { const int e = tid + i * 512, n = e >> 4, c16 = e & 15; *(LAS u32x4*)(Vs + n * 288 + c16 * 16) = vt[i]; }
        if (tid < 128) { float sq = 0.f;
#pragma unroll
            for (int i = 0; i < 4; ++i) sq += (pq[i][0] + pq[i][1]) + (pq[i][2] + pq[i][3]);
            rsv[tid] = rsqrtf(sq * (1.f / D) + EPS); }
        __syncthreads();
        bf16x8 af[4];
#pragma unroll
        for (int ks = 0; ks < 4; ++ks) { const int k0 = 32 * ks + 8 * fq; const f32x4 a0 = wa[ks][0], a1 = wa[ks][1]; const f32x4 r0 = *(const LAS f32x4*)(rsv + k0), r1 = *(const LAS f32x4*)(rsv + k0 + 4);
            u32x4 w; w.x = pk2(a0[0] * r0[0], a0[1] * r0[1]); w.y = pk2(a0[2] * r0[2], a0[3] * r0[3]); w.z = pk2(a1[0] * r1[0], a1[1] * r1[1]); w.w = pk2(a1[2] * r1[2], a1[3] * r1[3]);
            af[ks] = __builtin_bit_cast(bf16x8, w); }
        u32x4 uw[4]; f32x4 gvv[8]; const float bsv = bsn;
#pragma unroll
        for (int cb = 0; cb < 4; ++cb) { uw[cb] = uwn[cb]; gvv[2 * cb] = gvn[2 * cb]; gvv[2 * cb + 1] = gvn[2 * cb + 1]; }
        asm volatile("" ::: "memory");
        if (item + G < nitems) SGU_LOAD(item + G);
        const int q = fr >> 2, pq2 = fr & 3;
#pragma unroll
        for (int cb = 0; cb < 4; ++cb) {
            f32x4 acc0 = {0.f, 0.f, 0.f, 0.f}, acc1 = {0.f, 0.f, 0.f, 0.f};
#pragma unroll
            for (int ks = 0; ks < 4; ++ks) {
                LAS unsigned char* ap = Vs + (32 * ks + 8 * fq + q) * 288 + (32 * cb + 8 * pq2) * 2;
                const v4i16_t lo = __builtin_amdgcn_ds_read_tr16_b64_v4i16((LAS v4i16_t*)ap), hi = __builtin_amdgcn_ds_read_tr16_b64_v4i16((LAS v4i16_t*)(ap + 4 * 288));
                const v4i16_t lo1 = __builtin_amdgcn_ds_read_tr16_b64_v4i16((LAS v4i16_t*)(ap + 8)), hi1 = __builtin_amdgcn_ds_read_tr16_b64_v4i16((LAS v4i16_t*)(ap + 8 + 4 * 288));
                const bf16x8 vf = {lo[0], lo[1], lo[2], lo[3], hi[0], hi[1], hi[2], hi[3]}, vf1 = {lo1[0], lo1[1], lo1[2], lo1[3], hi1[0], hi1[1], hi1[2], hi1[3]};
                acc0 = __builtin_amdgcn_mfma_f32_16x16x32_bf16(vf, af[ks], acc0, 0, 0, 0);
                acc1 = __builtin_amdgcn_mfma_f32_16x16x32_bf16(vf1, af[ks], acc1, 0, 0, 0);
            }
            const int col = g * 128 + 32 * cb + 8 * fq; const size_t off = (size_t)(row0 + m) * RP + col;
            const f32x4 gv0 = gvv[2 * cb], gv1 = gvv[2 * cb + 1]; const u32x4 uwv = uw[cb];
#define BFLO(x) __builtin_bit_cast(float, (x) << 16)
#define BFHI(x) __builtin_bit_cast(float, (x) & 0xffff0000u)
            u32x4 w;
            w.x = pk2(BFLO(uwv.x) * (acc0[0] * gv0[0] + bsv), BFHI(uwv.x) * (acc0[1] * gv0[1] + bsv)); w.y = pk2(BFLO(uwv.y) * (acc0[2] * gv0[2] + bsv), BFHI(uwv.y) * (acc0[3] * gv0[3] + bsv));
            w.z = pk2(BFLO(uwv.z) * (acc1[0] * gv1[0] + bsv), BFHI(uwv.z) * (acc1[1] * gv1[1] + bsv)); w.w = pk2(BFLO(uwv.w) * (acc1[2] * gv1[2] + bsv), BFHI(uwv.w) * (acc1[3] * gv1[3] + bsv));
#undef BFLO
#undef BFHI
            *(u32x4*)(Og + off) = w;
        }
    }
#undef SGU_LOAD
    __syncthreads();
}

__device__ __forceinline__ void p0_transpose_item(const float* W, int K, int N, bf16_t* WT, int ldw, int row_off, float* scr, int item, int lane) {
    const int nblk = N / 32, kb = item / nblk, nb = item % nblk, k0 = 64 * kb, n0 = 32 * nb;
    float wv[32];
#pragma unroll
    for (int i = 0; i < 32; ++i) wv[i] = __builtin_nontemporal_load(&W[(size_t)(k0 + 2 * i + (lane >> 5)) * N + n0 + (lane & 31)]);
#pragma unroll
    for (int i = 0; i < 32; ++i) scr[(2 * i + (lane >> 5)) * 33 + (lane & 31)] = wv[i];
    asm volatile("s_waitcnt lgkmcnt(0)" ::: "memory");
    const int c = lane & 7;
#pragma unroll
    for (int j = 0; j < 4; ++j) { const int n = (lane >> 3) + 8 * j; const float* s = scr + (8 * c) * 33 + n;
        u32x4 o; o.x = pk2(s[0 * 33], s[1 * 33]); o.y = pk2(s[2 * 33], s[3 * 33]); o.z = pk2(s[4 * 33], s[5 * 33]); o.w = pk2(s[6 * 33], s[7 * 33]);
        *(u32x4*)(WT + (size_t)(row_off + n0 + n) * ldw + k0 + 8 * c) = o; }
    asm volatile("s_waitcnt lgkmcnt(0)" ::: "memory");
}

template <int PART> __device__ __forceinline__ void p0_weights(const Frame& F, const Params& p, int rank, int nranks) {
    PHASE_IDS
    float* scr = F.lds + wave * (64 * 33);
    const int gw = rank * NWAVES + wave, NGW = nranks * NWAVES;
    constexpr int I_QKV = 16 * 48, I_WO_ = 16 * 32, I_POOL = 4 * 8, I_WIN = 16 * 64, I_WOUT = 16 * 32, I_UP = 16 * 176, I_DN = 44 * 32;
#define P0_UP(l, r_) p0_transpose_item(IN(I_WUP) + (size_t)(l) * D * FF2, D, FF2, WSP(bf16_t, WS_WUP) + (size_t)(l) * FF2 * RP, RP, 0, scr, (r_), lane)
#define P0_QKV(j, r_) p0_transpose_item(IN(I_WQKV) + (size_t)(j) * D * QKVW, D, QKVW, WSP(bf16_t, WS_WQKV) + (size_t)(j) * QKVW * RP, RP, 0, scr, (r_), lane)
    if (PART == 0) {
        for (int it = gw; it < I_QKV + I_WO_ + 2 * I_UP; it += NGW) {
            int r = it;
            if (r < I_QKV) { P0_QKV(0, r); continue; } r -= I_QKV;
            if (r < I_WO_) { p0_transpose_item(IN(I_WO), D, D, WSP(bf16_t, WS_WO), RP, 0, scr, r, lane); continue; } r -= I_WO_;
            { const int l = r / I_UP; P0_UP(l, r % I_UP); }
        }
    } else if (PART == 1) {
        for (int it = gw; it < I_WO_ + 4 * I_POOL + I_WOUT + 4 * I_DN; it += NGW) {
            int r = it;
            if (r < I_WO_) { p0_transpose_item(IN(I_WO) + (size_t)D * D, D, D, WSP(bf16_t, WS_WO) + (size_t)D * RP, RP, 0, scr, r, lane); continue; } r -= I_WO_;
            if (r < 4 * I_POOL) { const int g = r / I_POOL; p0_transpose_item(IN(I_POOLW) + (size_t)g * 65536, 256, 256, WSP(bf16_t, WS_WPOOL), RPP, g * 256, scr, r % I_POOL, lane); continue; } r -= 4 * I_POOL;
            if (r < I_WOUT) { p0_transpose_item(IN(I_SWOUT), D, D, WSP(bf16_t, WS_WOUT), RP, 0, scr, r, lane); continue; } r -= I_WOUT;
            { const int l = r / I_DN; p0_transpose_item(IN(I_WDN) + (size_t)l * FF * D, FF, D, WSP(bf16_t, WS_WDN) + (size_t)l * D * FF, FF, 0, scr, r % I_DN, lane); }
        }
    } else if (PART == 2) {
        for (int it = gw; it < I_WIN; it += NGW) p0_transpose_item(IN(I_SWIN), D, 2048, WSP(bf16_t, WS_WIN), RP, 0, scr, it, lane);
    } else if (PART == 3) {
        for (int it = gw; it < I_UP; it += NGW) P0_UP(2, it);
    } else {
        for (int it = gw; it < I_QKV + I_UP; it += NGW) { if (it < I_QKV) P0_QKV(1, it); else P0_UP(3, it - I_QKV); }
    }
#undef P0_UP
#undef P0_QKV
}

__device__ __forceinline__ void p0_mod(const Frame& F, const Params& p, int layer, int rank, int nranks) {
    PHASE_IDS
    float* sv = F.lds;
    float* red = F.lds + 5 * 1024;
    const float* cvec = IN(I_C); const float* cctx = IN(I_CCTX); const float* ada_w = IN(I_ADAW); const float* ada_b = IN(I_ADAB); float* MOD = WSP(float, WS_MOD);
    for (int i = tid; i < 5 * 1024; i += NT) { const int v = i >> 10, k = i & 1023; const float xv = v < 4 ? cvec[v * D + k] : cctx[k]; sv[i] = silu_f(xv); }
    __syncthreads();
    const int cg4 = tid & 7, kr = tid >> 3;
    for (int item = rank; item < 192; item += nranks) {
        const int n0 = item * 32;
        const float* W = ada_w + (size_t)layer * D * 6144 + n0 + cg4 * 4;
        float acc[5][4];
#pragma unroll
        for (int v = 0; v < 5; ++v)
#pragma unroll
            for (int j = 0; j < 4; ++j) acc[v][j] = 0.f;
#pragma unroll 8
        for (int k = kr; k < D; k += 64) {
            const f32x4 w_ = __builtin_nontemporal_load((const f32x4*)(W + (size_t)k * 6144)); const float4 w = {w_[0], w_[1], w_[2], w_[3]};
#pragma unroll
            for (int v = 0; v < 5; ++v) { const float s = sv[v * 1024 + k]; acc[v][0] += s * w.x; acc[v][1] += s * w.y; acc[v][2] += s * w.z; acc[v][3] += s * w.w; }
        }
        __syncthreads();
#pragma unroll
        for (int v = 0; v < 5; ++v)
#pragma unroll
            for (int j = 0; j < 4; ++j) red[(kr * 5 + v) * 32 + cg4 * 4 + j] = acc[v][j];
        __syncthreads();
        if (tid < 160) {
            const int v = tid >> 5, col = tid & 31;
            float s = 0.f;
            for (int q = 0; q < 64; ++q) s += red[(q * 5 + v) * 32 + col];
            MOD[(size_t)(layer * 5 + v) * 6144 + n0 + col] = s + ada_b[layer * 6144 + n0 + col];
        }
        __syncthreads();
    }
}

__device__ __forceinline__ void final_norm(const Frame& F, const float* fnw) {
    PHASE_IDS
    const bf16_t* XB = WSP(bf16_t, WS_XB);
    for (int r2 = bid * 8 + wave; r2 < NLAT / 2; r2 += G * 8) {
        u32x2 w[2][4];
#pragma unroll
        for (int q = 0; q < 2; ++q)
#pragma unroll
            for (int j = 0; j < 4; ++j) w[q][j] = *(const u32x2*)(XB + (size_t)(2 * r2 + q) * RP + j * 256 + lane * 4);
#pragma unroll
        for (int q = 0; q < 2; ++q) { float* orow = F.X + (size_t)(2 * r2 + q) * D; f32x4 xv[4]; float ss = 0.f;
#pragma unroll
            for (int j = 0; j < 4; ++j) { xv[j] = unpkh4(w[q][j]); ss += (xv[j][0] * xv[j][0] + xv[j][1] * xv[j][1]) + (xv[j][2] * xv[j][2] + xv[j][3] * xv[j][3]); }
            const float rs = rsqrtf(wave_sum(ss) * (1.f / D) + EPS);
#pragma unroll
            for (int j = 0; j < 4; ++j) { const int c = j * 256 + lane * 4; __builtin_nontemporal_store(xv[j] * rs * *(const f32x4*)(fnw + c), (f32x4*)(orow + c)); } }
    }
}


__device__ __forceinline__ void p0_rope(const Frame& F) {
    PHASE_IDS
    if (bid < 16 && tid < 64) { float* rc = WSP(float, WS_ROPE); float* rsn = rc + 1024;
        { const int i = bid * 64 + tid; const int pos = i >> 4, fi = i & 15; const float ang = (float)pos * powf(10000.f, -(float)fi / 16.f); rc[i] = cosf(ang); rsn[i] = sinf(ang); } }
}
__device__ __forceinline__ void attn_phase(const Frame& F, const float* qg, const float* kg, bool with_ctx) {
    PHASE_IDS
    float gqm = 0.f, gkm = 0.f;
    for (int i = 0; i < HD; ++i) { gqm = fmaxf(gqm, fabsf(qg[i])); gkm = fmaxf(gkm, fabsf(kg[i])); }
    const float m2 = 8.f * gqm * gkm * 1.4426950408889634f;
    bf16_t* Q = WSP(bf16_t, WS_Q); const bf16_t* K = WSP(bf16_t, WS_K); const bf16_t* V = WSP(bf16_t, WS_V);
    const int vcu = (G % 8 == 0) ? (bid % 8) * (G / 8) + bid / 8 : bid;
    for (int s = vcu; s < 256; s += G) {
        const int pair = s >> 4, b = pair >> 2, kvh = pair & 3, qb = s & 15;
        attn_body::attn_unit(b * L + qb * 256, kvh * 4, 4, b * (LC + L), kvh, (LC + L) / 64, m2, Q, K, V, (char*)F.lds);
    }
    if (with_ctx) for (int s = vcu; s < 64; s += G) { const int b = s >> 4, h = s & 15; attn_body::attn_unit(NLAT + b * LC, h, 1, b * (LC + L), h >> 2, LC / 64, m2, Q, K, V, (char*)F.lds); }
}


template <int SET> __device__ __forceinline__ void bias_gemv(const Frame& F, int rank, int nranks) {
    PHASE_IDS
    const int gw = rank * NWAVES + wave, NGW = nranks * NWAVES;
    const float* MOD = WSP(float, WS_MOD); float* BW = WSP(float, WS_BIASW);
    LAS bf16_t* shb = (LAS bf16_t*)F.lds3;
    constexpr int NSEG = SET == 1 ? 1 : 2; constexpr int SEGA = SET == 0 ? 0 : SET == 1 ? 4 : SET == 2 ? 2 : 1, SEGB = SET == 0 ? 3 : SET == 2 ? 5 : 6;
    for (int i = tid; i < NSEG * 5 * 256; i += NT) { const int si = i / 1280, r = i % 1280, v = r >> 8, k4 = (r & 255) * 4;
        const int seg = si == 0 ? SEGA : SEGB;
        const int layer = seg < 2 ? 3 * seg : seg == 2 ? 2 : seg - 3, part = seg < 3 ? 0 : 3;
        const f32x4 x = *(const f32x4*)(MOD + ((size_t)(layer * 5 + v) * 6 + part) * D + k4);
        u32x2 w; w.x = pk2(x[0], x[1]); w.y = pk2(x[2], x[3]); *(LAS u32x2*)(shb + (seg * 5 + v) * 1024 + k4) = w; }
    __syncthreads();
    const int fr = lane & 15, fq = lane >> 4;
    constexpr int NG_QKV = QKVW / 16, NG_WIN = 2048 / 16, NG_UP = FF2 / 16, NGA = SEGA < 2 ? NG_QKV : SEGA == 2 ? NG_WIN : NG_UP, NG_ALL = NGA + (NSEG == 2 ? NG_UP : 0);
    for (int gi = gw; gi < NG_ALL; gi += NGW) {
        int seg, grp; const bf16_t* Wt; int N;
        if (gi < NGA) { seg = SEGA; grp = gi; } else { seg = SEGB; grp = gi - NGA; }
        if (seg < 2) { Wt = WSP(bf16_t, WS_WQKV) + (size_t)seg * QKVW * RP; N = QKVW; } else if (seg == 2) { Wt = WSP(bf16_t, WS_WIN); N = 2048; } else { Wt = WSP(bf16_t, WS_WUP) + (size_t)(seg - 3) * FF2 * RP; N = FF2; }
        const bf16_t* wrow = Wt + (size_t)(grp * 16 + fr) * RP + 8 * fq;
        const LAS bf16_t* srow = shb + (seg * 5 + (fr < 5 ? fr : 0)) * 1024 + 8 * fq;
        f32x4 acc = {0.f, 0.f, 0.f, 0.f};
#pragma unroll
        for (int kb = 0; kb < 4; ++kb) { bf16x8 bfr[8];
#pragma unroll
            for (int j = 0; j < 8; ++j) bfr[j] = *(const bf16x8*)(wrow + (kb * 8 + j) * 32);
#pragma unroll
            for (int j = 0; j < 8; ++j) { bf16x8 afr = *(const LAS bf16x8*)(srow + (kb * 8 + j) * 32); if (fr >= 5) afr = (bf16x8){0, 0, 0, 0, 0, 0, 0, 0};
                acc = __builtin_amdgcn_mfma_f32_16x16x32_bf16(afr, bfr[j], acc, 0, 0, 0); } }
        const int n = grp * 16 + fr; float* out = seg < 2 ? BW + BW_QKV + (size_t)seg * 5 * QKVW : seg == 2 ? BW + BW_WIN : BW + BW_UP + (size_t)(seg - 3) * 5 * FF2;
        const int half = n >= FF, f = n - half * FF;
#pragma unroll
        for (int reg = 0; reg < 4; ++reg) { const int v = 4 * fq + reg;
            if (v < 5) { if (seg < 3) out[(size_t)v * N + n] = acc[reg]; else out[((size_t)v * 22 + (f >> 7)) * 256 + half * 128 + (f & 127)] = acc[reg]; } }
    }
    __syncthreads();
}

__device__ __forceinline__ void p1_prep(const Frame& F, const Params& p) {
    PHASE_IDS
    const int gw = bid * NWAVES + wave, NGW = G * NWAVES;
    const float* MOD = WSP(float, WS_MOD); float* BW = WSP(float, WS_BIASW);
    bias_gemv<0>(F, bid, G);
    {
        const float* cw = IN(I_CONVW); const float* cb = IN(I_CONVB); float* CP = BW + BW_CONVP;
        for (int i = bid * NT + tid; i < 4 * 22 * 1024; i += G * NT) { const int l = i / (22 * 1024), r = i % (22 * 1024), pn = r >> 10, k = (r >> 8) & 3, half = (r >> 7) & 1, e = r & 127;
            const int col = half * FF + pn * 128 + e; CP[i] = (k < 3 ? cw[(size_t)(l * 3 + k) * FF2 + col] : cb[(size_t)l * FF2 + col]) * (half ? -1.4426950408889634f : -0.6931471805599453f); }
        if (bid == 0) { const float* qg = IN(I_QG); const float* kg = IN(I_KG); float* GP = BW + BW_GAINP;
            for (int i = tid; i < 512; i += NT) { const int j = i >> 8, e = i & 255; GP[i] = e < 64 ? qg[j * 64 + e] : e < 128 ? kg[j * 64 + e - 64] : 0.f; } }
    }
    {
        const float* xl = IN(I_X); const float* xc = IN(I_CTX); const float* nw = IN(I_NORMW); bf16_t* H = WSP(bf16_t, WS_H); float* PARTX = WSP(float, WS_PARTX);
        for (int r2 = gw; r2 < NTOK / 2; r2 += NGW) {
            f32x4 xv[2][4]; float ss[2] = {0.f, 0.f};
#pragma unroll
            for (int q = 0; q < 2; ++q) { const int r = 2 * r2 + q; const float* xr = r < NLAT ? xl + (size_t)r * D : xc + (size_t)(r - NLAT) * D;
#pragma unroll
                for (int jj = 0; jj < 4; ++jj) xv[q][jj] = __builtin_nontemporal_load((const f32x4*)(xr + jj * 256 + lane * 4)); }
#pragma unroll
            for (int q = 0; q < 2; ++q) { const int r = 2 * r2 + q; const float* sc = MOD + ((size_t)vidx(r) * 6 + 1) * D;
#pragma unroll
                for (int jj = 0; jj < 4; ++jj) { const int c = jj * 256 + lane * 4; const f32x4 x = xv[q][jj];
                    ss[q] += (x[0] * x[0] + x[1] * x[1]) + (x[2] * x[2] + x[3] * x[3]);
                    const f32x4 hv = x * (*(const f32x4*)(nw + c)) * (*(const f32x4*)(sc + c) + 1.f);
                    u32x2 w; w.x = pk2(hv[0], hv[1]); w.y = pk2(hv[2], hv[3]); *(u32x2*)(H + (size_t)r * RP + c) = w;
                    u32x2 xw; xw.x = pkh2(x[0], x[1]); xw.y = pkh2(x[2], x[3]); *(u32x2*)(WSP(bf16_t, WS_XB) + (size_t)r * RP + c) = xw; }
                const float t = wave_sum(ss[q]);
                if (lane < 4) PARTX[(size_t)r * 4 + lane] = lane == 0 ? t : 0.f; }
        }
    }
}

template <int WIN> __device__ __forceinline__ void pool_rows(const bf16_t* Hs, const LAS float* rsl, bf16_t* P, int r0, int half, int c, int sbase, int Ls) {
    f32x4 pre[32];
    u32x2 raw[31];
#pragma unroll
    for (int i = 0; i < 31; ++i) { int row = r0 + 16 * half - 8 + i; row = row < 0 ? 0 : (row > NTOK - 1 ? NTOK - 1 : row); raw[i] = *(const u32x2*)(Hs + (size_t)row * RP + c); }
    pre[0] = (f32x4){0.f, 0.f, 0.f, 0.f};
#pragma unroll
    for (int i = 0; i < 31; ++i) { const float rsv = rsl[16 * half + i];
        const f32x4 v = {__builtin_bit_cast(float, raw[i].x << 16), __builtin_bit_cast(float, raw[i].x & 0xffff0000u), __builtin_bit_cast(float, raw[i].y << 16), __builtin_bit_cast(float, raw[i].y & 0xffff0000u)};
        pre[i + 1] = pre[i] + v * rsv; }
#pragma unroll
    for (int q = 0; q < 16; ++q) {
        const int i = q + 8;
        const int t = r0 + 16 * half + q - sbase;
        int lo = t - WIN / 2; if (lo < 0) lo = 0;
        int hi = t + WIN - WIN / 2 - 1; if (hi > Ls - 1) hi = Ls - 1;
        const float ic = 1.f / (float)(hi - lo + 1);
        const f32x4 wsum = pre[i + WIN - WIN / 2] - pre[i - WIN / 2], self = pre[i + 1] - pre[i];
        const f32x4 o = wsum * ic - self;
        u32x2 w; w.x = pk2(o[0], o[1]); w.y = pk2(o[2], o[3]);
        *(u32x2*)(P + (size_t)(r0 + 16 * half + q) * RP + c) = w;
    }
}
__device__ __forceinline__ void pool_prep2(const Frame& F, const bf16_t* Hs, const float* PARTX, bf16_t* P) {
    PHASE_IDS
    LAS float* rsl = (LAS float*)F.lds3;
    const int half = tid >> 8, c = (tid & 255) * 4, g = (wave & 3);
    for (int tile = bid; tile < NTOK / 32; tile += G) {
        const int r0 = tile * 32; int sbase, Ls;
        if (r0 < NLAT) { sbase = r0 & ~(L - 1); Ls = L; } else { sbase = NLAT + ((r0 - NLAT) & ~(LC - 1)); Ls = LC; }
        __syncthreads();
        if (tid < 48) { const int rr = r0 - 8 + tid; float rsv = 0.f;
            if (rr >= sbase && rr < sbase + Ls) { const f32x4 q = *(const f32x4*)(PARTX + (size_t)rr * 4);
                rsv = rsqrtf(((q[0] + q[1]) + (q[2] + q[3])) * (1.f / D) + EPS); }
            rsl[tid] = rsv; }
        __syncthreads();
        if (g == 0) pool_rows<2>(Hs, rsl, P, r0, half, c, sbase, Ls);
        else if (g == 1) pool_rows<4>(Hs, rsl, P, r0, half, c, sbase, Ls);
        else if (g == 2) pool_rows<8>(Hs, rsl, P, r0, half, c, sbase, Ls);
        else pool_rows<16>(Hs, rsl, P, r0, half, c, sbase, Ls);
    }
    __syncthreads();
}

__device__ __forceinline__ void pool_prep_units(const Frame& F, const pg8::StaticOrder& S, const bf16_t* Hs, const float* PARTX, bf16_t* P) {
    PHASE_IDS
    LAS float* rsl = (LAS float*)F.lds3;
    for (int i = 0; ; ++i) { pg8::Unit u; if (!S.next(i, u)) break;
        const int rt = u.pm * 256, g = u.pn; int sbase, Ls;
        if (rt < NLAT) { sbase = rt & ~(L - 1); Ls = L; } else { sbase = NLAT + ((rt - NLAT) & ~(LC - 1)); Ls = LC; }
        __syncthreads();
        if (tid < 272) { const int rr = rt - 8 + tid; float rsv = 0.f;
            if (rr >= sbase && rr < sbase + Ls) { const f32x4 q = *(const f32x4*)(PARTX + (size_t)rr * 4);
                rsv = rsqrtf(((q[0] + q[1]) + (q[2] + q[3])) * (1.f / D) + EPS); }
            rsl[tid] = rsv; }
        __syncthreads();
        const int c = g * 256 + lane * 4;
#pragma unroll 1
        for (int k = 0; k < 2; ++k) { const int rb = wave + 8 * k;
            if (g == 0) pool_rows<2>(Hs, rsl, P, rt, rb, c, sbase, Ls);
            else if (g == 1) pool_rows<4>(Hs, rsl, P, rt, rb, c, sbase, Ls);
            else if (g == 2) pool_rows<8>(Hs, rsl, P, rt, rb, c, sbase, Ls);
            else pool_rows<16>(Hs, rsl, P, rt, rb, c, sbase, Ls); }
    }
    asm volatile("s_waitcnt vmcnt(0)" ::: "memory");
    __syncthreads();
}

__device__ __forceinline__ void final_fused(const Frame& F, const pg8::StreamOrder& S, const float* fnw) {
    PHASE_IDS
    pg8::Unit u; if (!S.next(0, u)) return;
    const int rt = u.pm * 256, c0 = u.pn * 256;
    LAS float* rsl = (LAS float*)F.lds3;
    asm volatile("s_waitcnt vmcnt(0)" ::: "memory"); __syncthreads();
    if (tid == 0) { unsigned* cw = (unsigned*)(F.ws + WS_ZERO) + u.pm * 16; __hip_atomic_fetch_add(cw, 1u, __ATOMIC_RELAXED, __HIP_MEMORY_SCOPE_AGENT); unsigned sp = 0;
        while (__hip_atomic_load(cw, __ATOMIC_RELAXED, __HIP_MEMORY_SCOPE_AGENT) < 4u) { __builtin_amdgcn_s_sleep(1); if (++sp > (1u << 22)) break; }
        __builtin_amdgcn_fence(__ATOMIC_ACQUIRE, "agent"); }
    __syncthreads();
    if (tid < 256) { const f32x4 q = *(const f32x4*)(WSP(float, WS_PARTX) + (size_t)(rt + tid) * 4); rsl[tid] = rsqrtf(((q[0] + q[1]) + (q[2] + q[3])) * (1.f / D) + EPS); }
    __syncthreads();
    const bf16_t* XB = WSP(bf16_t, WS_XB); const f32x4 fw = *(const f32x4*)(fnw + c0 + lane * 4);
#pragma unroll 1
    for (int rb = 0; rb < 2; ++rb) {
        u32x2 w[16];
#pragma unroll
        for (int i = 0; i < 16; ++i) w[i] = *(const u32x2*)(XB + (size_t)(rt + wave + NWAVES * (16 * rb + i)) * RP + c0 + lane * 4);
#pragma unroll
        for (int i = 0; i < 16; ++i) { const int r = wave + NWAVES * (16 * rb + i);
            __builtin_nontemporal_store(unpkh4(w[i]) * rsl[r] * fw, (f32x4*)(F.X + (size_t)(rt + r) * D + c0 + lane * 4)); }
    }
}

__global__ void __launch_bounds__(NT, 2) fwd_kernel(Params p) {
    extern __shared__ __attribute__((aligned(16))) unsigned char lds_raw[];
    cg::grid_group grid = cg::this_grid();
    Frame F;
    F.ws = p.ws; F.X = p.out;
    F.lds3 = (LAS unsigned char*)lds_raw; F.lds = (float*)lds_raw;
    const int G = gridDim.x, bid = blockIdx.x;
    for (int u = threadIdx.x; u < (LDS_BYTES - LDSCTL_OFF) / 4; u += NT) ((LAS unsigned*)(F.lds3 + LDSCTL_OFF))[u] = 0u;
    __syncthreads();
    volatile LAS unsigned* MISC = (volatile LAS unsigned*)(F.lds3 + MISC_OFF);
    XcdBarrier bar = xcd_barrier_post(WSP(unsigned, WS_CTL) + 1024, MISC + 8);
#define GRID_BAR() xcd_barrier(bar)
    const size_t STD_UNIT = (size_t)256 * RP * 2, STD_HALF = (size_t)128 * RP * 2;

    p0_weights<0>(F, p, (G == 256) ? (((bid & 64) ? 0 : 128) + (bid & 63) + ((bid >> 7) << 6)) : bid, G);
    __syncthreads();
    p0_mod(F, p, 0, bid, G); p0_mod(F, p, 1, (bid + G / 2) % G, G);
    p0_rope(F);
    GRID_BAR();
    p1_prep(F, p);
    GRID_BAR();
    if (p.ws == nullptr) grid.sync();
    for (int layer = 0; layer < DEPTH; ++layer) {
        int lg = G, lb = bid; asm volatile("" : "+s"(lg), "+s"(lb));
        const int kind = layer % 3, j = layer / 3; const bool last = layer == DEPTH - 1;
        const int nrows_res = last ? NLAT : NTOK;
        const float* mod_layer = WSP(float, WS_MOD) + (size_t)layer * 5 * 6144;
        if (kind == 0) {
            { PHASE_IDS const float* rt_ = WSP(float, WS_ROPE); *(LAS f32x4*)(F.lds3 + ROPE_OFF + tid * 16) = *(const f32x4*)(rt_ + tid * 4); }
            { pg8::Gemm g{WSP(bf16_t, WS_H), WSP(bf16_t, WS_WQKV) + (size_t)j * QKVW * RP, RP, RP, D, 0, STD_UNIT, (size_t)16 * RP * 2}; pg8::StaticOrder S; S.init(NTOK, QKVW, lg, lb);
              EpiQKV E{WSP(bf16_t, WS_Q), WSP(bf16_t, WS_K), (WS_V - WS_K) / 2, WSP(float, WS_BIASW) + BW_GAINP + (size_t)j * 256, WSP(float, WS_PARTX), WSP(float, WS_BIASW) + BW_QKV + (size_t)j * 5 * QKVW, (LAS float*)(F.lds3 + PRM_OFF), (const LAS float*)(F.lds3 + ROPE_OFF)};
              pg8::gemm_phase<EpiQKV, pg8::StaticOrder, true>(F.lds3, g, S, E); }
            if (layer == 0) { int fi = (NTOK / 256) * (QKVW / 256) - G; if (fi < 0 || fi >= G) fi = 0;
                if (bid >= fi) { __syncthreads(); p0_weights<1>(F, p, bid - fi, G - fi); } }
            GRID_BAR();
            attn_phase(F, IN(I_QG) + j * HD, IN(I_KG) + j * HD, !last);
            GRID_BAR();
            { pg8::Gemm g{WSP(bf16_t, WS_Q), WSP(bf16_t, WS_WO) + (size_t)j * D * RP, RP, RP, D, 0, STD_UNIT, STD_HALF}; pg8::StreamOrder S0, S; S0.init(nrows_res, D, D, lg, lb, 0); S.init(nrows_res, D, D, lg, lb, 1);
              EpiResid<false> E{WSP(bf16_t, WS_XB), mod_layer, 2, nullptr, nullptr, WSP(bf16_t, WS_H), WSP(float, WS_PARTX), IN(I_NORMW) + (size_t)(layer * 2 + 1) * D, mod_layer, 4, (LAS float*)(F.lds3 + XB_OFF + 2048), (LAS float*)(F.lds3 + PRM_OFF)};
              EpiTailT<EpiResid<false>> ET{WSP(float, WS_BIG1), (unsigned*)(F.ws + WS_SFLAG + (size_t)j * SFLAG_PHASE)}; pg8::gemm_phase<EpiTailT<EpiResid<false>>, pg8::StreamOrder, true>(F.lds3, g, S0, ET);
              EpiHead<EpiResid<false>> ES{E, WSP(float, WS_BIG1), (unsigned*)(F.ws + WS_SFLAG + (size_t)j * SFLAG_PHASE), F.lds3};
              pg8::gemm_phase<EpiHead<EpiResid<false>>, pg8::StreamOrder, true>(F.lds3, g, S, ES); }
            GRID_BAR();
        } else if (kind == 1) {
            { pg8::Gemm g{WSP(bf16_t, WS_BIG2), WSP(bf16_t, WS_WPOOL), RP, RPP, 256, (size_t)256 * 2, (size_t)256 * RPP * 2, (size_t)128 * RPP * 2}; pg8::StaticOrder S; S.init(nrows_res, D, lg, lb);
              pool_prep_units(F, S, WSP(bf16_t, WS_H), WSP(float, WS_PARTX), WSP(bf16_t, WS_BIG2));
              EpiResid<true> E{WSP(bf16_t, WS_XB), mod_layer, 2, IN(I_POOLB) + (size_t)j * D, IN(I_POOLS) + (size_t)j * D, WSP(bf16_t, WS_H), WSP(float, WS_PARTX), IN(I_NORMW) + (size_t)(layer * 2 + 1) * D, mod_layer, 4, (LAS float*)(F.lds3 + XB_OFF + 2048), (LAS float*)(F.lds3 + PRM_OFF)};
              pg8::gemm_phase<EpiResid<true>, pg8::StaticOrder, true>(F.lds3, g, S, E); }
            { const int nwg_ = (nrows_res / 256) * 4; int fi = nwg_ - ((nwg_ - 1) / G) * G; if (fi < 0 || fi >= G) fi = 0;
              if (bid >= fi && layer + 1 < DEPTH) { __syncthreads(); p0_mod(F, p, layer + 1, bid - fi, G - fi); __syncthreads(); p0_weights<3>(F, p, bid - fi, G - fi); } }
            GRID_BAR();
        } else {
            { pg8::Gemm g{WSP(bf16_t, WS_H), WSP(bf16_t, WS_WIN), RP, RP, D, 0, STD_UNIT, STD_HALF}; pg8::StaticOrder S; S.init(nrows_res, 2048, lg, lb);
              EpiGelu E{WSP(bf16_t, WS_SU), WSP(bf16_t, WS_SV), WSP(float, WS_SPART), WSP(float, WS_PARTX), WSP(float, WS_BIASW) + BW_WIN, (LAS float*)(F.lds3 + PRM_OFF)}; pg8::gemm_phase<EpiGelu, pg8::StaticOrder, true>(F.lds3, g, S, E); }
            { const int nwg_ = (nrows_res / 256) * 8; int fi = nwg_ - ((nwg_ - 1) / G) * G; if (fi < 0 || fi >= G) fi = 0;
              if (bid >= fi && layer + 1 < DEPTH) { __syncthreads(); p0_mod(F, p, layer + 1, bid - fi, G - fi); __syncthreads(); p0_weights<4>(F, p, bid - fi, G - fi); } }
            GRID_BAR();
            sgu_spatial(F, IN(I_SWS) + (size_t)j * 8 * 16384, IN(I_SBS) + (size_t)j * 8 * 128, IN(I_SVG) + (size_t)j * D, WSP(bf16_t, WS_SU), WSP(bf16_t, WS_SV), WSP(float, WS_SPART), WSP(bf16_t, WS_BIG2), nrows_res);
            GRID_BAR();
            { pg8::Gemm g{WSP(bf16_t, WS_BIG2), WSP(bf16_t, WS_WOUT), RP, RP, D, 0, STD_UNIT, STD_HALF}; pg8::StreamOrder S0, S; S0.init(nrows_res, D, D, lg, lb, 0); S.init(nrows_res, D, D, lg, lb, 1);
              EpiResid<false> E{WSP(bf16_t, WS_XB), mod_layer, 2, nullptr, nullptr, WSP(bf16_t, WS_H), WSP(float, WS_PARTX), IN(I_NORMW) + (size_t)(layer * 2 + 1) * D, mod_layer, 4, (LAS float*)(F.lds3 + XB_OFF + 2048), (LAS float*)(F.lds3 + PRM_OFF)};
              EpiTailT<EpiResid<false>> ET{WSP(float, WS_BIG1), (unsigned*)(F.ws + WS_SFLAG + (size_t)2 * SFLAG_PHASE)}; pg8::gemm_phase<EpiTailT<EpiResid<false>>, pg8::StreamOrder, true>(F.lds3, g, S0, ET);
              EpiHead<EpiResid<false>> ES{E, WSP(float, WS_BIG1), (unsigned*)(F.ws + WS_SFLAG + (size_t)2 * SFLAG_PHASE), F.lds3};
              pg8::gemm_phase<EpiHead<EpiResid<false>>, pg8::StreamOrder, true>(F.lds3, g, S, ES); }
            GRID_BAR();
        }
        const bool fuse_fin = last && G * 256 == NLAT * 4;
        { pg8::Gemm g{WSP(bf16_t, WS_H), WSP(bf16_t, WS_WUP) + (size_t)layer * FF2 * RP, RP, RP, D, 0, (size_t)128 * RP * 2, (size_t)FF * RP * 2}; pg8::StaticOrder S; S.init(nrows_res, FF2, lg, lb);
          EpiUpConv E{WSP(bf16_t, WS_BIG1), WSP(float, WS_EDGE), WSP(float, WS_BIASW) + BW_CONVP + (size_t)layer * 22 * 1024, (LAS float*)(F.lds3 + XB_OFF), WSP(float, WS_PARTX), WSP(float, WS_BIASW) + BW_UP + (size_t)layer * 5 * FF2, (LAS float*)(F.lds3 + PRM_OFF)};
          pg8::gemm_phase<EpiUpConv, pg8::StaticOrder, true>(F.lds3, g, S, E); }
        if (!last) { const int nwg_ = (nrows_res / 256) * 22; int fi = nwg_ - ((nwg_ - 1) / G) * G; if (fi < 0 || fi >= G) fi = 0;
            if (bid >= fi) { __syncthreads(); if (layer == 0) { bias_gemv<1>(F, bid - fi, G - fi); p0_weights<2>(F, p, bid - fi, G - fi); } else if (layer == 1) bias_gemv<2>(F, bid - fi, G - fi); else bias_gemv<3>(F, bid - fi, G - fi); } }
        GRID_BAR();
        ffn_fixup(F, IN(I_CONVW) + (size_t)layer * 3 * FF2, IN(I_CONVB) + (size_t)layer * FF2, WSP(float, WS_EDGE), WSP(bf16_t, WS_BIG1));
        GRID_BAR();
        { pg8::Gemm g{WSP(bf16_t, WS_BIG1), WSP(bf16_t, WS_WDN) + (size_t)layer * D * FF, FF, FF, FF, 0, (size_t)256 * FF * 2, (size_t)128 * FF * 2}; pg8::StreamOrder S0, S; S0.init(nrows_res, D, FF, lg, lb, 0); S.init(nrows_res, D, FF, lg, lb, 1);
          EpiResid<false, true> E{WSP(bf16_t, WS_XB), mod_layer, 5, nullptr, nullptr, last ? nullptr : WSP(bf16_t, WS_H), WSP(float, WS_PARTX), IN(I_NORMW) + (size_t)((layer + 1) * 2) * D, WSP(float, WS_MOD) + (size_t)(layer + 1) * 5 * 6144, fuse_fin ? 99 : 1, (LAS float*)(F.lds3 + XB_OFF + 2048), (LAS float*)(F.lds3 + PRM_OFF)};
          EpiTailT<EpiResid<false, true>> ET{WSP(float, WS_BIG2), (unsigned*)(F.ws + WS_SFLAG + (size_t)(3 + layer) * SFLAG_PHASE)}; pg8::gemm_phase<EpiTailT<EpiResid<false, true>>, pg8::StreamOrder, true>(F.lds3, g, S0, ET);
              EpiHead<EpiResid<false, true>> ES{E, WSP(float, WS_BIG2), (unsigned*)(F.ws + WS_SFLAG + (size_t)(3 + layer) * SFLAG_PHASE), F.lds3};
              pg8::gemm_phase<EpiHead<EpiResid<false, true>>, pg8::StreamOrder, true>(F.lds3, g, S, ES);
              if (fuse_fin) { final_fused(F, S, IN(I_FNORM)); return; } }
        GRID_BAR();
    }
    final_norm(F, IN(I_FNORM));
}

extern "C" void kernel_launch(void* const* d_in, const int* in_sizes, int n_in, void* d_out, int out_size, void* d_ws, size_t ws_size, hipStream_t stream) {
    constexpr size_t kDynLds = LDS_BYTES;
    static int grid_blocks = 0;
    if (!grid_blocks) {
        int dev = 0, cus = 0, per_cu = 0;
        (void)hipGetDevice(&dev);
        (void)hipDeviceGetAttribute(&cus, hipDeviceAttributeMultiprocessorCount, dev);
        (void)hipFuncSetAttribute((const void*)fwd_kernel, hipFuncAttributeMaxDynamicSharedMemorySize, (int)kDynLds);
        (void)hipOccupancyMaxActiveBlocksPerMultiprocessor(&per_cu, fwd_kernel, NT, kDynLds);
        if (per_cu < 1) fprintf(stderr, "occupancy query returned %d\n", per_cu);
        grid_blocks = cus;
        if (ws_size < WS_END) fprintf(stderr, "workspace too small: %zu < %zu\n", ws_size, (size_t)WS_END);
    }
    (void)hipMemsetAsync((char*)d_ws + WS_CTL, 0, CTL_ZERO_BYTES, stream);
    Params p{};
    for (int i = 0; i < 24; ++i) p.in[i] = (const float*)d_in[i];
    p.out = (float*)d_out; p.ws = (unsigned char*)d_ws;
    void* args[] = {&p};
    hipError_t e = hipLaunchCooperativeKernel((void*)fwd_kernel, dim3(grid_blocks), dim3(NT), args, kDynLds, stream);
    if (e != hipSuccess) fprintf(stderr, "cooperative launch failed: %s (grid %d)\n", hipGetErrorString(e), grid_blocks);
}
```

Before: 2.363 ms.

## Precompute scheduler units in LDS, scalarize DMA bases, vectorize GELU epilogue, simplify barrier

Several micro-optimizations bundled together. The GEMM phase caches the first eight static-schedule units per wave in an LDS table so the next-unit lookup avoids recomputation. It pins global base pointers in scalar registers for the LDS DMA loads, zeroes the accumulators with v_mov_b64, and drops two redundant zero-adds in the attention softmax sum. The GELU epilogue is vectorized as packed f32x4 math, and the cross-block barrier now has the last arriver bump only the top generation, with each waiter then bumping its own XGEN counter. That barrier change alters synchronization semantics (== instead of <=) and could add latency or hang risk if generations fall out of step.

```diff
diff --git a/kernel.hip b/kernel.hip
--- a/kernel.hip
+++ b/kernel.hip
@@ -89,27 +89,29 @@
     const int aoff = lds_byte(wr * 64 + fr, fq * 8), boff = lds_byte(wc * 32 + fr, fq * 8);
 #define PG8_SA(b, h) (((b) * 2 + (h)) * HTB)
 #define PG8_SB(b, h) ((4 + (b) * 2 + (h)) * HTB)
-#define PG8_STAGE(bufoff, gbase, voff) do { _Pragma("unroll") for (int _i = 0; _i < 2; ++_i) \
-        __builtin_amdgcn_global_load_lds((const unsigned*)((const char*)(gbase) + (voff)[_i]), (LAS unsigned*)(lds + (bufoff) + ldsw + _i * 8192), 16, 0, 0); } while (0)
+#define PG8_STAGE(bufoff, gbase, voff) do { const char* gb_ = (const char*)(gbase); asm volatile("" : "+s"(gb_)); _Pragma("unroll") for (int _i = 0; _i < 2; ++_i) \
+        __builtin_amdgcn_global_load_lds((const unsigned*)(gb_ + (voff)[_i]), (LAS unsigned*)(lds + (bufoff) + ldsw + _i * 8192), 16, 0, 0); } while (0)
 #define PG8_LDA(dst, b, h) do { _Pragma("unroll") for (int m = 0; m < 4; ++m) _Pragma("unroll") for (int k = 0; k < 2; ++k) dst[m][k] = *(const LAS bf16x8*)(lds + PG8_SA(b, h) + aoff + m * 2048 + k * 1024); } while (0)
 #define PG8_LDB(dst, b, h) do { _Pragma("unroll") for (int n = 0; n < 2; ++n) _Pragma("unroll") for (int k = 0; k < 2; ++k) dst[n][k] = *(const LAS bf16x8*)(lds + PG8_SB(b, h) + boff + n * 2048 + k * 1024); } while (0)
 #define PG8_MMA(ai, bj, At, Bt) do { __builtin_amdgcn_s_setprio(1); _Pragma("unroll") for (int m = 0; m < 4; ++m) _Pragma("unroll") for (int n = 0; n < 2; ++n) _Pragma("unroll") for (int k = 0; k < 2; ++k) \
         acc[ai][bj][m][n] = __builtin_amdgcn_mfma_f32_16x16x32_bf16(Bt[n][k], At[m][k], acc[ai][bj][m][n], 0, 0, 0); __builtin_amdgcn_s_setprio(0); } while (0)
+#define PG8_ZERO_ACC() do { _Pragma("unroll") for (int a_ = 0; a_ < 2; ++a_) _Pragma("unroll") for (int b_ = 0; b_ < 2; ++b_) _Pragma("unroll") for (int m_ = 0; m_ < 4; ++m_) _Pragma("unroll") for (int n_ = 0; n_ < 2; ++n_) { \
+        typedef unsigned long long u64x2_t __attribute__((ext_vector_type(2))); unsigned long long z0_, z1_; asm volatile("v_mov_b64 %0, 0\n\tv_mov_b64 %1, 0" : "=v"(z0_), "=v"(z1_)); \
+        u64x2_t q_; q_.x = z0_; q_.y = z1_; acc[a_][b_][m_][n_] = __builtin_bit_cast(f32x4, q_); } } while (0)
 #define PG8_WAIT_V(n) asm volatile("s_waitcnt vmcnt(" #n ")" ::: "memory")
 #define PG8_WAIT_L(n) asm volatile("s_waitcnt lgkmcnt(" #n ")" ::: "memory")
 #define PG8_BAR __builtin_amdgcn_s_barrier()
 #define PG8_SCHED __builtin_amdgcn_sched_barrier(0)
     Unit cur, nxt; int ui = 0;
     if (!S.next(0, cur)) return;
+    typedef int i32x4_t __attribute__((ext_vector_type(4))); typedef int i32x2_t __attribute__((ext_vector_type(2)));
+    LAS int* stab = (LAS int*)(lds + STAGE_BYTES + 512);
+    constexpr bool USE_TAB = __is_same(Sched, StaticOrder) && Epi::sched_tab;
+    if constexpr (USE_TAB) { Unit tu; tu.pm = 0; tu.pn = 0; const bool ok = S.next(wid + 1, tu);
+      if (lane == 0) *(LAS i32x2_t*)(stab + wid * 2) = (i32x2_t){ok ? tu.pm : -1, tu.pn};
+      asm volatile("s_waitcnt lgkmcnt(0)" ::: "memory"); }
     f32x4 acc[2][2][4][2];
-#pragma unroll
-    for (int a = 0; a < 2; ++a)
-#pragma unroll
-        for (int b = 0; b < 2; ++b)
-#pragma unroll
-            for (int m = 0; m < 4; ++m)
-#pragma unroll
-                for (int n = 0; n < 2; ++n) acc[a][b][m][n] = (f32x4){0.f, 0.f, 0.f, 0.f};
+    PG8_ZERO_ACC();
     bf16x8 At[4][2], B0[2][2], B1[2][2];
     const char* cA = (const char*)g.A + (size_t)cur.pm * tstepA + (size_t)cur.pn * g.a_pn_step + (size_t)cur.kt0 * kstep; const char* cB = (const char*)g.Bt + (size_t)cur.pn * g.b_unit_step + (size_t)cur.kt0 * kstep;
     int nt = cur.nkt ? cur.nkt : nt_full;
@@ -120,9 +122,14 @@
     PG8_STAGE(PG8_SB(1, 0), cB + kstep, voffB); PG8_STAGE(PG8_SA(1, 0), cA + kstep, voffA); PG8_STAGE(PG8_SB(1, 1), cB + hstepB + kstep, voffB);
     PG8_WAIT_V(6); PG8_BAR;
     for (;;) {
-        const bool has_next = S.next(ui + 1, nxt);
+        bool has_next;
+        if constexpr (!USE_TAB) has_next = S.next(ui + 1, nxt);
+        else if (ui >= 8) has_next = S.next(ui + 1, nxt);
+        else { const i32x2_t v_ = *(const LAS i32x2_t*)(stab + ui * 2);
+            nxt.pm = __builtin_amdgcn_readfirstlane(v_.x); nxt.pn = __builtin_amdgcn_readfirstlane(v_.y); nxt.kt0 = 0; nxt.nkt = 0; nxt.rng = 0; nxt.role = 0; has_next = nxt.pm >= 0; }
         const char* nA = has_next ? (const char*)g.A + (size_t)nxt.pm * tstepA + (size_t)nxt.pn * g.a_pn_step + (size_t)nxt.kt0 * kstep : cA; const char* nB = has_next ? (const char*)g.Bt + (size_t)nxt.pn * g.b_unit_step + (size_t)nxt.kt0 * kstep : cB;
         for (int t = 0; t < nt; t += 2) {
+            asm volatile("" : "+v"(voffA[0]), "+v"(voffA[1]), "+v"(voffB[0]), "+v"(voffB[1]));
             const bool last = (t == nt - 2);
             const char* a1 = cA + (size_t)(t + 1) * kstep;
             const char* a2 = last ? nA : cA + (size_t)(t + 2) * kstep; const char* b2 = last ? nB : cB + (size_t)(t + 2) * kstep;
@@ -140,14 +147,7 @@
         { int t2 = threadIdx.x; asm volatile("" : "+v"(t2));
           const int wid2 = __builtin_amdgcn_readfirstlane(t2 >> 6), lane2 = t2 & 63; E(acc, cur, wid2 >> 2, wid2 & 3, lane2 & 15, lane2 >> 4, ui & 1); }
         if (!has_next) break;
-#pragma unroll
-        for (int a = 0; a < 2; ++a)
-#pragma unroll
-            for (int b = 0; b < 2; ++b)
-#pragma unroll
-                for (int m = 0; m < 4; ++m)
-#pragma unroll
-                    for (int n = 0; n < 2; ++n) acc[a][b][m][n] = (f32x4){0.f, 0.f, 0.f, 0.f};
+        PG8_ZERO_ACC();
         cur = nxt; cA = nA; cB = nB; ++ui; nt = cur.nkt ? cur.nkt : nt_full;
         { int l2 = threadIdx.x; asm volatile("" : "+v"(l2)); l2 &= 63; E.prefetch(cur, wid, l2, ui & 1); }
         if constexpr (ALIGN_EPI) { if (wr == 1) PG8_BAR; }
@@ -161,6 +161,7 @@
 #undef PG8_LDA
 #undef PG8_LDB
 #undef PG8_MMA
+#undef PG8_ZERO_ACC
 #undef PG8_WAIT_V
 #undef PG8_WAIT_L
 #undef PG8_BAR
@@ -179,6 +180,8 @@
 constexpr float C2 = 0.125f * 1.4426950408889634f;
 __device__ __forceinline__ void glds16(const void* gsrc, unsigned lds_dst) { unsigned keep;
     asm volatile("s_mov_b32 %0, m0\n\ts_mov_b32 m0, %2\n\ts_nop 0\n\tglobal_load_lds_dwordx4 %1, off\n\ts_mov_b32 m0, %0" : "=&s"(keep) : "v"(gsrc), "s"(lds_dst) : "memory"); }
+__device__ __forceinline__ void glds16s(const void* sbase, unsigned voff, unsigned lds_dst) { unsigned keep;
+    asm volatile("s_mov_b32 %0, m0\n\ts_mov_b32 m0, %3\n\ts_nop 0\n\tglobal_load_lds_dwordx4 %1, %2\n\ts_mov_b32 m0, %0" : "=&s"(keep) : "v"(voff), "s"(sbase), "s"(lds_dst) : "memory"); }
 typedef float f32x2_t __attribute__((ext_vector_type(2))); typedef __bf16 bf16x2_t __attribute__((ext_vector_type(2)));
 __device__ __forceinline__ unsigned cvtpk_s(float lo, float hi) { f32x2_t v = {lo, hi}; bf16x2_t b = __builtin_convertvector(v, bf16x2_t); return __builtin_bit_cast(unsigned, b); }
 #define WAIT_BAR(N) asm volatile("s_waitcnt vmcnt(" #N ") lgkmcnt(0)\n\ts_barrier" ::: "memory")
@@ -221,11 +224,11 @@
     const unsigned lds0 = (unsigned)(uintptr_t)shm;
     float* wsf = (float*)(shm + LDS_WS) + wid * 64;
     const int kkey = 8 * wid + (lane >> 3);
-    const bf16_t* ksrc = Kh + (long)kkey * KP + (((lane & 7) ^ ((kkey >> 1) & 7)) * 8);
-    const bf16_t* vsrc = Vh + (long)(16 * (wid & 3) + (lane >> 2)) * KP + (wid >> 2) * 32 + (lane & 3) * 8;
+    const unsigned kvoff = (unsigned)(kkey * KP + (((lane & 7) ^ ((kkey >> 1) & 7)) * 8)) * 2u;
+    const unsigned vvoff = (unsigned)((16 * (wid & 3) + (lane >> 2)) * KP + (wid >> 2) * 32 + (lane & 3) * 8) * 2u;
     const unsigned kdst = lds0 + LDS_K + wid * 1024, vdst = lds0 + LDS_V + wid * 1024;
-#define DMA_K(t, slot) glds16(ksrc + (long)(t) * KVBLK * KP, (unsigned)__builtin_amdgcn_readfirstlane(kdst + (slot)))
-#define DMA_V(t, slot) glds16(vsrc + (long)(t) * KVBLK * KP, (unsigned)__builtin_amdgcn_readfirstlane(vdst + (slot)))
+#define DMA_K(t, slot) glds16s(Kh + (long)(t) * KVBLK * KP, kvoff, (unsigned)__builtin_amdgcn_readfirstlane(kdst + (slot)))
+#define DMA_V(t, slot) glds16s(Vh + (long)(t) * KVBLK * KP, vvoff, (unsigned)__builtin_amdgcn_readfirstlane(vdst + (slot)))
     const int TT = nh * NT; int kt3 = 4 % NT, vt1 = 2 % NT;
     const unsigned qst = lds0 + LDS_QST + wid * 4096;
 #define DMA_Q(hh) do { const bf16_t* qn_ = Q + (size_t)(qrow0 + wid * QBLK) * DM + (hh) * 64 + (long)r32 * DM + hi * 8; _Pragma("unroll") for (int d0 = 0; d0 < 4; ++d0) glds16(qn_ + d0 * 16, (unsigned)__builtin_amdgcn_readfirstlane(qst + d0 * 1024)); } while (0)
@@ -260,6 +263,7 @@
 #define VFR(i) (bf16x8){vlo[i][0], vlo[i][1], vlo[i][2], vlo[i][3], vhi[i][0], vhi[i][1], vhi[i][2], vhi[i][3]}
 #define PIN(x) asm volatile("" : "+v"(x))
 #define GAPA(MF, A0, A1, A2, A3, W0, W1, PW) do { MF; sacc += A0; sacc += A1; sacc += A2; sacc += A3; PIN(sacc); W0; W1; PIN(PW); SBAR(); } while (0)
+#define GAPA2(MF, A0, A1, W0, W1, PW) do { MF; sacc += A0; sacc += A1; PIN(sacc); W0; W1; PIN(PW); SBAR(); } while (0)
 #define EX(v) __builtin_amdgcn_exp2f(v)
 #define GAPB(MF, X, B) do { MF; X[B] = EX(X[B]); X[B + 1] = EX(X[B + 1]); X[B + 2] = EX(X[B + 2]); X[B + 3] = EX(X[B + 3]); PIN(X); SBAR(); } while (0)
 #define VRD(i) do { vlo[i] = vtr(vp_ + (((i) >> 2) * 4096 + ((i) & 3) * 1024)); vhi[i] = vtr(vp_ + (((i) >> 2) * 4096 + ((i) & 3) * 1024 + 512)); } while (0)
@@ -275,7 +279,7 @@
     VRD(2); SBAR(); GAPA(C0 = MF32(kf[4], qr[2], C0),   P1[2], P1[3], P1[4], P1[5],     pw2[0] = PKW(P1, 0), pw2[1] = PKW(P1, 2), pw2); \
     VRD(6); SBAR(); GAPA(C1 = MF32(kf[5], qr[2], C1),   P1[6], P1[7], P1[8], P1[9],     pw2[2] = PKW(P1, 4), pw2[3] = PKW(P1, 6), pw2); \
     VRD(3); SBAR(); GAPA(C0 = MF32(kf[6], qr[3], C0),   P1[10], P1[11], P1[12], P1[13], pw3[0] = PKW(P1, 8), pw3[1] = PKW(P1, 10), pw3); \
-    VRD(7); SBAR(); GAPA(C1 = MF32(kf[7], qr[3], C1),   P1[14], P1[15], 0.f, 0.f,       pw3[2] = PKW(P1, 12), pw3[3] = PKW(P1, 14), pw3); \
+    VRD(7); SBAR(); GAPA2(C1 = MF32(kf[7], qr[3], C1),  P1[14], P1[15],                 pw3[2] = PKW(P1, 12), pw3[3] = PKW(P1, 14), pw3); \
     l_reg += sacc; \
     if (GK) { DMA_K(kt3, sl_cur); } if (GV) { DMA_V(vt1, sl_next); } kt3 = (kt3 + 1 == NT) ? 0 : kt3 + 1; vt1 = (vt1 + 1 == NT) ? 0 : vt1 + 1; \
     SBAR(); \
@@ -337,6 +341,7 @@
 #undef VFR
 #undef PIN
 #undef GAPA
+#undef GAPA2
 #undef GAPB
 #undef EX
 #undef VRD
@@ -386,6 +391,7 @@
               PRM_OFF = XB_OFF + 12288  , PRM_STRIDE = 9728,
               ROPE_OFF = XB_OFF + 2048  , LDS_BYTES = PRM_OFF + 2 * PRM_STRIDE;
 static_assert(LDS_BYTES <= 163840, "LDS");
+static_assert(pg8::STAGE_BYTES == LDSCTL_OFF && MISC_OFF + 64 <= LDSCTL_OFF + 512 && LDSCTL_OFF + 768 <= XB_OFF, "scheduler table [LDSCTL_OFF + 512, + 768)");
 
 #define XB_TMO      128
 #define XB_XCNT(j)  (256  + 64 * (j))
@@ -435,15 +441,13 @@
             asm volatile("s_waitcnt vmcnt(0)" ::: "memory");
             const unsigned og = xb_add(&bar[XB_TOP], 1u);
             const unsigned tg = og / nx;
-            if (og + 1u == (tg + 1u) * nx) {
-#pragma unroll
-                for (unsigned j = 0; j < 16; ++j) (void)xb_add(&bar[XB_XGEN(j)], 1u);
-                (void)xb_add(&bar[XB_TOPGEN], 1u);
-            } else XB_SPIN(xb_ld(&bar[XB_TOPGEN]) <= tg, bar);
+            if (og + 1u == (tg + 1u) * nx) xb_add(&bar[XB_TOPGEN], 1u);
+            else XB_SPIN(xb_ld(&bar[XB_TOPGEN]) == tg, bar);
             __builtin_amdgcn_fence(__ATOMIC_ACQUIRE, "agent");
+            xb_add(&bar[XB_XGEN(bx)], 1u);
             asm volatile("s_waitcnt vmcnt(0)" ::: "memory");
         } else {
-            XB_SPIN(xb_ld(&bar[XB_XGEN(bx)]) <= gen, bar);
+            XB_SPIN(xb_ld(&bar[XB_XGEN(bx)]) == gen, bar);
             __builtin_amdgcn_fence(__ATOMIC_ACQUIRE, "agent");
             asm volatile("s_waitcnt vmcnt(0)" ::: "memory");
         }
@@ -486,6 +490,7 @@
 }
 template <bool POOL, bool FINM = false>
 struct EpiResid {
+    static constexpr bool sched_tab = true;
     static __host__ __device__ __forceinline__ int brow(int R) { const int rho = R & 31, n = rho >> 4, i = rho & 15; return (R & ~31) + 8 * (i >> 2) + 4 * n + (i & 3); }
     bf16_t* X  ; const float* mod_layer; int part; const float* bias; const float* scale;
     bf16_t* Hn; float* PARTX; const float* nwn; const float* modn; int partn; LAS float* sred  ; LAS float* prm;
@@ -548,6 +553,7 @@
 
 
 template <class Epi> struct EpiTailT {
+    static constexpr bool sched_tab = true;
     static __host__ __device__ __forceinline__ int brow(int R) { return Epi::brow(R); }
     __device__ __forceinline__ void prefetch(const pg8::Unit&, int, int, int) const {}
     float* slab; unsigned* flags;
@@ -568,6 +574,7 @@
     }
 };
 template <class Epi> struct EpiHead {
+    static constexpr bool sched_tab = true;
     static __host__ __device__ __forceinline__ int brow(int R) { return Epi::brow(R); }
     __device__ __forceinline__ void prefetch(const pg8::Unit& u, int wid, int lane, int pbuf) const { E.prefetch(u, wid, lane, pbuf); }
     Epi E; const float* slab; unsigned* flags; LAS unsigned char* lds3  ;
@@ -600,6 +607,7 @@
 };
 
 struct EpiQKV {
+    static constexpr bool sched_tab = true;
     static __host__ __device__ __forceinline__ int brow(int R) { const int wc = R >> 5, n = (R >> 4) & 1, i = R & 15, fq = i >> 2, reg = i & 3; return 64 * wc + 32 * (fq >> 1) + 8 * (fq & 1) + 4 * n + reg; }
     bf16_t* Q; bf16_t* K; size_t kv_stride  ; const float* gainp  ; const float* PARTX; const float* bw  ; LAS float* prm; const LAS float* rope;
     __device__ __forceinline__ void prefetch(const pg8::Unit& u, int wid, int lane, int pbuf) const {
@@ -706,6 +714,7 @@
     r = (f32x4){r0, r1, r2, r3};
 }
 struct EpiUpConv {
+    static constexpr bool sched_tab = true;
     static __host__ __device__ __forceinline__ int brow(int R) { const int rho = R & 31, n = rho >> 4, i = rho & 15; return (R & ~31) + 8 * (i >> 2) + 4 * n + (i & 3); }
     bf16_t* G; float* EDGE; const float* convp  ; LAS float* xb; const float* PARTX; const float* bwp  ; LAS float* prm;
     __device__ __forceinline__ void prefetch(const pg8::Unit& u, int wid, int lane, int pbuf) const {
@@ -808,6 +817,7 @@
 
 __device__ __forceinline__ float gelu_fast(float x) { const float u = x * __builtin_fmaf(x * x, -2.885390081777927f * 0.7978845608028654f * 0.044715f, -2.885390081777927f * 0.7978845608028654f); return x * __builtin_amdgcn_rcpf(1.f + __builtin_amdgcn_exp2f(u)); }
 struct EpiGelu {
+    static constexpr bool sched_tab = true;
     static __host__ __device__ __forceinline__ int brow(int R) { const int rho = R & 31, n = rho >> 4, i = rho & 15; return (R & ~31) + 8 * (i >> 2) + 4 * n + (i & 3); }
     bf16_t* U; bf16_t* V; float* PART; const float* PARTX; const float* bw  ; LAS float* prm;
     __device__ __forceinline__ void prefetch(const pg8::Unit& u, int wid, int lane, int pbuf) const {
@@ -831,16 +841,20 @@
 #pragma unroll
         for (int ai = 0; ai < 2; ++ai)
 #pragma unroll
-            for (int m = 0; m < 4; ++m) { const int r = rt + wr * 64 + fr + ai * 128 + m * 16; float ss = 0.f;
+            for (int m = 0; m < 4; ++m) { const int r = rt + wr * 64 + fr + ai * 128 + m * 16; f32x4 ssv = {0.f, 0.f, 0.f, 0.f};
 #pragma unroll
                 for (int bj = 0; bj < 2; ++bj) { float z[8];
 #pragma unroll
-                    for (int n = 0; n < 2; ++n)
-#pragma unroll
-                        for (int e = 0; e < 4; ++e) { z[4 * n + e] = gelu_fast(acc[ai][bj][m][n][e]); ss += z[4 * n + e] * z[4 * n + e]; }
+                    for (int n = 0; n < 2; ++n) {
+                        const f32x4 x = acc[ai][bj][m][n]; const f32x4 uu = x * ((x * x) * (-2.885390081777927f * 0.7978845608028654f * 0.044715f) + (-2.885390081777927f * 0.7978845608028654f));
+                        f32x4 den; den[0] = __builtin_amdgcn_exp2f(uu[0]); den[1] = __builtin_amdgcn_exp2f(uu[1]); den[2] = __builtin_amdgcn_exp2f(uu[2]); den[3] = __builtin_amdgcn_exp2f(uu[3]);
+                        den = den + 1.f;
+                        f32x4 rc; rc[0] = __builtin_amdgcn_rcpf(den[0]); rc[1] = __builtin_amdgcn_rcpf(den[1]); rc[2] = __builtin_amdgcn_rcpf(den[2]); rc[3] = __builtin_amdgcn_rcpf(den[3]);
+                        const f32x4 zz = x * rc; ssv = ssv + zz * zz;
+                        z[4 * n + 0] = zz[0]; z[4 * n + 1] = zz[1]; z[4 * n + 2] = zz[2]; z[4 * n + 3] = zz[3]; }
                     u32x4 w; w.x = pk2(z[0], z[1]); w.y = pk2(z[2], z[3]); w.z = pk2(z[4], z[5]); w.w = pk2(z[6], z[7]);
                     *(u32x4*)(dstb + (unsigned)(r * RP + colt + bj * 128)) = w; }
-                if (isv) { ss += __shfl_xor(ss, 16); ss += __shfl_xor(ss, 32); if (fq == 0) PART[(unsigned)(r * 16 + (u.pn - 4) * 4 + wc)] = ss; }
+                if (isv) { float ss = (ssv[0] + ssv[1]) + (ssv[2] + ssv[3]); ss += __shfl_xor(ss, 16); ss += __shfl_xor(ss, 32); if (fq == 0) PART[(unsigned)(r * 16 + (u.pn - 4) * 4 + wc)] = ss; }
             }
     }
 };
```

Result: no change. 2.347 ms (-0.7%).
